# Kernel tuning notes

Hardware: AMD Instinct MI355X
Metric: run time of the kernel (lower is better)

## Reference

```python
"""Hybrid bidirectional encoder trunk (1 layer) applied to two request groups with shared weights.

Per layer: RMSNorm -> one combined input projection whose columns are partitioned into
  [MLA q-latent | MLA kv-latent | MLA shared rotary key | dilated-attention q,k,v (3 groups) |
   memory cross-attention q | 3 branch gates]
three parallel token-mixer branches (multi-head latent attention, LongNet dilated sliding-window
attention with T5 relative bias, cross-attention into 256 memory tokens), each projected to D_MODEL,
merged by per-channel sigmoid gates, one output projection, residual add; then RMSNorm -> squared-ReLU
MLP -> residual add.  Final RMSNorm.

Inputs:  x_prompt (BATCH, SEQ, D_MODEL), x_sample (DEC_BATCH, DEC_SEQ, D_MODEL),
         mem_prompt (BATCH, 256, D_MODEL), mem_sample (DEC_BATCH, 256, D_MODEL), weights.
Outputs: (y_prompt (BATCH, SEQ, D_MODEL), y_sample (DEC_BATCH, DEC_SEQ, D_MODEL)).
"""
import jax, jax.numpy as jnp
from jax import lax
import numpy as np

D_MODEL = 2048
BATCH = 2
SEQ = 8192
DEPTH = 1
DEC_BATCH = 8
DEC_SEQ = 4096

N_MEM = 256
MLA_HEADS = 12
Q_LORA = 512
KV_LORA = 512
QK_NOPE = 128
QK_ROPE = 64
V_HEAD = 128
ROPE_THETA = 10000.0
DIL_PAIRS = ((128, 1), (512, 4), (2048, 16))
DIL_GROUPS = 3
DIL_HEADS_PER_GROUP = 4
DIL_HEADS = DIL_GROUPS * DIL_HEADS_PER_GROUP
DIL_HEAD_DIM = 128
X_HEADS = 4
X_HEAD_DIM = 256
NUM_BUCKETS = 32
MAX_DISTANCE = 1024
D_FF = 4 * D_MODEL
N_BRANCH = 3
Q_BLOCK = 128
EPS = 1e-6
NEG_INF = -1e30

SPLIT_SIZES = (Q_LORA, KV_LORA, QK_ROPE, 3 * DIL_HEADS * DIL_HEAD_DIM, X_HEADS * X_HEAD_DIM, N_BRANCH * D_MODEL)
D_IN = Q_LORA + KV_LORA + QK_ROPE + 3 * DIL_HEADS * DIL_HEAD_DIM + X_HEADS * X_HEAD_DIM + N_BRANCH * D_MODEL


def rms_norm(x, g):
    x32 = x.astype(jnp.float32)
    y = x32 * lax.rsqrt(jnp.mean(x32 * x32, axis=-1, keepdims=True) + EPS)
    return (y * g.astype(jnp.float32)).astype(x.dtype)


def apply_rope(x, pos):
    half = QK_ROPE // 2
    inv = 1.0 / (ROPE_THETA ** (jnp.arange(half, dtype=jnp.float32) / half))
    ang = pos.astype(jnp.float32)[:, None] * inv[None, :]
    cos = jnp.cos(ang)[:, None, :]
    sin = jnp.sin(ang)[:, None, :]
    x32 = x.astype(jnp.float32)
    x1, x2 = x32[..., :half], x32[..., half:]
    return jnp.concatenate([x1 * cos - x2 * sin, x2 * cos + x1 * sin], axis=-1).astype(x.dtype)


def t5_bucket(rel):
    nb = NUM_BUCKETS // 2
    ret = (rel > 0).astype(np.int32) * nb
    n = np.abs(rel)
    max_exact = nb // 2
    large = max_exact + (np.log(np.maximum(n, 1) / max_exact) / np.log(MAX_DISTANCE / max_exact)
                         * (nb - max_exact)).astype(np.int32)
    large = np.minimum(large, nb - 1)
    return (ret + np.where(n < max_exact, n, large)).astype(np.int32)


def mla_attention(c_q, c_kv, k_rope, pos, g_qn, w_uq, g_kvn, w_ukv):
    B, S, _ = c_q.shape
    q = (rms_norm(c_q, g_qn) @ w_uq).reshape(B, S, MLA_HEADS, QK_NOPE + QK_ROPE)
    q = jnp.concatenate([q[..., :QK_NOPE], apply_rope(q[..., QK_NOPE:], pos)], axis=-1)
    kv = (rms_norm(c_kv, g_kvn) @ w_ukv).reshape(B, S, MLA_HEADS, QK_NOPE + V_HEAD)
    k_nope, v = kv[..., :QK_NOPE], kv[..., QK_NOPE:]
    k_pe = jnp.broadcast_to(apply_rope(k_rope[:, :, None, :], pos), (B, S, MLA_HEADS, QK_ROPE))
    k = jnp.concatenate([k_nope, k_pe], axis=-1)
    scale = (QK_NOPE + QK_ROPE) ** -0.5

    def block(q0):
        qb = lax.dynamic_slice_in_dim(q, q0, Q_BLOCK, axis=1)
        logits = jnp.einsum('bqhd,bkhd->bhqk', qb, k).astype(jnp.float32) * scale
        p = jax.nn.softmax(logits, axis=-1)
        return jnp.einsum('bhqk,bkhd->bqhd', p.astype(v.dtype), v)

    out = lax.map(block, jnp.arange(S // Q_BLOCK) * Q_BLOCK)
    return out.transpose(1, 0, 2, 3, 4).reshape(B, S, MLA_HEADS * V_HEAD)


def dilated_attention(q, k, v, rel_bias):
    B, S = q.shape[0], q.shape[1]
    scale = DIL_HEAD_DIM ** -0.5
    groups = []
    for g, (w, r) in enumerate(DIL_PAIRS):
        n_side = (w // 2) // r
        offs = np.arange(-n_side, n_side + 1, dtype=np.int32) * r
        pad = n_side * r
        kp = jnp.pad(k[:, :, g], ((0, 0), (pad, pad), (0, 0), (0, 0)))
        vp = jnp.pad(v[:, :, g], ((0, 0), (pad, pad), (0, 0), (0, 0)))
        bias = rel_bias[t5_bucket(offs)][:, g * DIL_HEADS_PER_GROUP:(g + 1) * DIL_HEADS_PER_GROUP].T
        groups.append((offs, pad, q[:, :, g], kp, vp, bias.astype(jnp.float32)))

    def block(q0):
        i = q0 + jnp.arange(Q_BLOCK)
        outs, lses = [], []
        for offs, pad, qg, kp, vp, bias in groups:
            kpos = i[:, None] + offs[None, :]
            kb = jnp.take(kp, kpos + pad, axis=1)
            vb = jnp.take(vp, kpos + pad, axis=1)
            qb = lax.dynamic_slice_in_dim(qg, q0, Q_BLOCK, axis=1)
            logits = jnp.einsum('bqhd,bqkhd->bhqk', qb, kb).astype(jnp.float32) * scale
            logits = logits + bias[None, :, None, :]
            valid = (kpos >= 0) & (kpos < S)
            logits = jnp.where(valid[None, None], logits, NEG_INF)
            m = jnp.max(logits, axis=-1, keepdims=True)
            p = jnp.exp(logits - m)
            s = jnp.sum(p, axis=-1, keepdims=True)
            outs.append(jnp.einsum('bhqk,bqkhd->bqhd', (p / s).astype(vb.dtype), vb))
            lses.append((m + jnp.log(s))[..., 0])
        alpha = jax.nn.softmax(jnp.stack(lses, axis=-1), axis=-1).transpose(0, 2, 1, 3)
        out = sum(alpha[..., gi, None].astype(outs[gi].dtype) * outs[gi] for gi in range(DIL_GROUPS))
        return out

    out = lax.map(block, jnp.arange(S // Q_BLOCK) * Q_BLOCK)
    return out.transpose(1, 0, 2, 3, 4).reshape(B, S, DIL_HEADS_PER_GROUP * DIL_HEAD_DIM)


def memory_cross_attention(q, mem_n, w_mkv):
    B, S = q.shape[0], q.shape[1]
    kv = (mem_n @ w_mkv).reshape(B, mem_n.shape[1], 2, X_HEADS, X_HEAD_DIM)
    k, v = kv[:, :, 0], kv[:, :, 1]
    logits = jnp.einsum('bshd,bmhd->bhsm', q, k).astype(jnp.float32) * (X_HEAD_DIM ** -0.5)
    p = jax.nn.softmax(logits, axis=-1)
    out = jnp.einsum('bhsm,bmhd->bshd', p.astype(v.dtype), v)
    return out.reshape(B, S, X_HEADS * X_HEAD_DIM)


def encoder_layer(x, mem, pos, rel_bias, g_attn, w_in, g_qn, w_uq, g_kvn, w_ukv, g_mem, w_mkv,
                  w_b_mla, w_b_dil, w_b_mem, w_out, g_mlp, w_up, w_down):
    B, S, _ = x.shape
    h = rms_norm(x, g_attn)
    proj = h @ w_in
    cuts = np.cumsum(SPLIT_SIZES)[:-1].tolist()
    c_q, c_kv, k_rope, dil_qkv, x_q, gate_logits = jnp.split(proj, cuts, axis=-1)

    o_mla = mla_attention(c_q, c_kv, k_rope, pos, g_qn, w_uq, g_kvn, w_ukv)
    dil = dil_qkv.reshape(B, S, 3, DIL_GROUPS, DIL_HEADS_PER_GROUP, DIL_HEAD_DIM)
    o_dil = dilated_attention(dil[:, :, 0], dil[:, :, 1], dil[:, :, 2], rel_bias)
    o_mem = memory_cross_attention(x_q.reshape(B, S, X_HEADS, X_HEAD_DIM), rms_norm(mem, g_mem), w_mkv)

    gates = jax.nn.sigmoid(gate_logits.astype(jnp.float32)).astype(x.dtype).reshape(B, S, N_BRANCH, D_MODEL)
    merged = (gates[:, :, 0] * (o_mla @ w_b_mla)
              + gates[:, :, 1] * (o_dil @ w_b_dil)
              + gates[:, :, 2] * (o_mem @ w_b_mem))
    x = x + merged @ w_out
    h = rms_norm(x, g_mlp)
    x = x + jnp.square(jax.nn.relu(h @ w_up)) @ w_down
    return x


def encoder_trunk(x, mem, rel_bias, g_attn, w_in, g_qn, w_uq, g_kvn, w_ukv, g_mem, w_mkv,
                  w_b_mla, w_b_dil, w_b_mem, w_out, g_mlp, w_up, w_down, g_final):
    pos = jnp.arange(x.shape[1])
    for l in range(DEPTH):
        x = encoder_layer(x, mem, pos, rel_bias, g_attn[l], w_in[l], g_qn[l], w_uq[l], g_kvn[l], w_ukv[l],
                          g_mem[l], w_mkv[l], w_b_mla[l], w_b_dil[l], w_b_mem[l], w_out[l],
                          g_mlp[l], w_up[l], w_down[l])
    return rms_norm(x, g_final)


def setup_inputs(seed: int = 0) -> dict:
    key = jax.random.key(seed)
    ks = jax.random.split(key, 32)
    f32 = jnp.float32

    def w(k, fan_in, shape):
        return jax.random.normal(k, shape, f32) * (fan_in ** -0.5)

    def gain(k, shape):
        return 1.0 + 0.02 * jax.random.normal(k, shape, f32)

    L = DEPTH
    return {
        "x_prompt": jax.random.normal(ks[0], (BATCH, SEQ, D_MODEL), f32),
        "x_sample": jax.random.normal(ks[1], (DEC_BATCH, DEC_SEQ, D_MODEL), f32),
        "mem_prompt": jax.random.normal(ks[2], (BATCH, N_MEM, D_MODEL), f32),
        "mem_sample": jax.random.normal(ks[3], (DEC_BATCH, N_MEM, D_MODEL), f32),
        "rel_bias": 0.5 * jax.random.normal(ks[4], (NUM_BUCKETS, DIL_HEADS), f32),
        "g_attn": gain(ks[5], (L, D_MODEL)),
        "w_in": w(ks[6], D_MODEL, (L, D_MODEL, D_IN)),
        "g_q_norm": gain(ks[7], (L, Q_LORA)),
        "w_uq": w(ks[8], Q_LORA, (L, Q_LORA, MLA_HEADS * (QK_NOPE + QK_ROPE))),
        "g_kv_norm": gain(ks[9], (L, KV_LORA)),
        "w_ukv": w(ks[10], KV_LORA, (L, KV_LORA, MLA_HEADS * (QK_NOPE + V_HEAD))),
        "g_mem": gain(ks[11], (L, D_MODEL)),
        "w_mem_kv": w(ks[12], D_MODEL, (L, D_MODEL, 2 * X_HEADS * X_HEAD_DIM)),
        "w_b_mla": w(ks[13], MLA_HEADS * V_HEAD, (L, MLA_HEADS * V_HEAD, D_MODEL)),
        "w_b_dil": w(ks[14], DIL_HEADS_PER_GROUP * DIL_HEAD_DIM, (L, DIL_HEADS_PER_GROUP * DIL_HEAD_DIM, D_MODEL)),
        "w_b_mem": w(ks[15], X_HEADS * X_HEAD_DIM, (L, X_HEADS * X_HEAD_DIM, D_MODEL)),
        "w_out": w(ks[16], D_MODEL, (L, D_MODEL, D_MODEL)),
        "g_mlp": gain(ks[17], (L, D_MODEL)),
        "w_up": w(ks[18], D_MODEL, (L, D_MODEL, D_FF)),
        "w_down": w(ks[19], D_FF, (L, D_FF, D_MODEL)),
        "g_final": gain(ks[20], (D_MODEL,)),
    }


def reference(x_prompt, x_sample, mem_prompt, mem_sample, rel_bias, g_attn, w_in, g_q_norm, w_uq,
              g_kv_norm, w_ukv, g_mem, w_mem_kv, w_b_mla, w_b_dil, w_b_mem, w_out, g_mlp, w_up, w_down,
              g_final):
    y_prompt = encoder_trunk(x_prompt, mem_prompt, rel_bias, g_attn, w_in, g_q_norm, w_uq, g_kv_norm, w_ukv,
                             g_mem, w_mem_kv, w_b_mla, w_b_dil, w_b_mem, w_out, g_mlp, w_up, w_down, g_final)
    y_sample = encoder_trunk(x_sample, mem_sample, rel_bias, g_attn, w_in, g_q_norm, w_uq, g_kv_norm, w_ukv,
                             g_mem, w_mem_kv, w_b_mla, w_b_dil, w_b_mem, w_out, g_mlp, w_up, w_down, g_final)
    return (y_prompt, y_sample)
```

## Files before the change

kernel.hip:

```cpp
#include <hip/hip_runtime.h>
#include <hip/hip_cooperative_groups.h>
#include <cstdio>
#include <cstdint>
#include <cmath>
namespace cg = cooperative_groups;
#ifndef PH
#define PH 0xffff
#endif
#ifndef DBL
#define DBL 0
#endif

#define LAS __attribute__((address_space(3)))
#define GAS __attribute__((address_space(1)))
typedef unsigned short bf16_t;
typedef short bf16x8 __attribute__((ext_vector_type(8)));
typedef short s16x4 __attribute__((ext_vector_type(4)));
typedef float f32x4 __attribute__((ext_vector_type(4)));
typedef float f32x2 __attribute__((ext_vector_type(2)));
typedef float f32x16 __attribute__((ext_vector_type(16)));
typedef unsigned u32x4 __attribute__((ext_vector_type(4)));
typedef unsigned u32x2 __attribute__((ext_vector_type(2)));

__device__ __forceinline__ float shx(float v, int lane, int mask) { return __int_as_float(__builtin_amdgcn_ds_bpermute((lane ^ mask) << 2, __float_as_int(v))); }
__device__ __forceinline__ int opaque_tid(int wv) { int l; asm volatile("v_mbcnt_lo_u32_b32 %0, -1, 0\n\tv_mbcnt_hi_u32_b32 %0, -1, %0" : "=v"(l)); return wv * 64 + l; }
constexpr int DM = 2048, MC = 8192, NCHUNK = 6, DFF = 8192;
constexpr int NPROJ = 13056;
constexpr int OFF_CQ = 0, OFF_CKV = 512, OFF_KR = 1024, OFF_DIL = 1280, OFF_XQ = 5888, OFF_GATE = 6912;
constexpr int NQ = 2304, NKV = 3072;
constexpr int NMEMROWS = 2560;
constexpr float EPS = 1e-6f;

constexpr size_t WS_CTL  = 0;
constexpr size_t WS_ROPE = 4096;
constexpr size_t WS_BIAS = WS_ROPE + (size_t)8192 * 32 * 8;
constexpr size_t WS_WIN  = WS_BIAS + 8192;
constexpr size_t WS_WUQ  = WS_WIN  + (size_t)NPROJ * 2048 * 2;
constexpr size_t WS_WUKV = WS_WUQ  + (size_t)NQ * 512 * 2;
constexpr size_t WS_WMKV = WS_WUKV + (size_t)NKV * 512 * 2;
constexpr size_t WS_WBM  = WS_WMKV + (size_t)2048 * 2048 * 2;
constexpr size_t WS_WBD  = WS_WBM  + (size_t)2048 * 1536 * 2;
constexpr size_t WS_WBX  = WS_WBD  + (size_t)2048 * 512 * 2;
constexpr size_t WS_WOUT = WS_WBX  + (size_t)2048 * 1024 * 2;
constexpr size_t WS_WUP  = WS_WOUT + (size_t)2048 * 2048 * 2;
constexpr size_t WS_WDN  = WS_WUP  + (size_t)8192 * 2048 * 2;
constexpr size_t WS_MEMN = WS_WDN  + (size_t)2048 * 8192 * 2;
constexpr size_t WS_MEMKV= WS_MEMN + (size_t)NMEMROWS * 2048 * 2;
constexpr size_t WS_H    = WS_MEMKV+ (size_t)NMEMROWS * 2048 * 2;
constexpr size_t WS_PROJ = WS_H    + (size_t)MC * 2048 * 2;
constexpr size_t WS_CQ   = WS_PROJ + (size_t)MC * NPROJ * 2;
constexpr size_t WS_CKV  = WS_CQ   + (size_t)MC * 512 * 2;
constexpr size_t WS_KPE  = WS_CKV  + (size_t)MC * 512 * 2;
constexpr size_t WS_Q    = WS_KPE  + (size_t)MC * 64 * 2;
constexpr size_t WS_KV   = WS_Q    + (size_t)MC * NQ * 2;
constexpr size_t WS_OMLA = WS_KV   + (size_t)MC * NKV * 2;
constexpr size_t WS_ODG  = WS_OMLA + (size_t)MC * 1536 * 2;
constexpr size_t WS_LSE  = WS_ODG  + (size_t)3 * MC * 512 * 4;
constexpr size_t WS_ODIL = WS_LSE  + (size_t)3 * MC * 4 * 4;
constexpr size_t WS_OMEM = WS_ODIL + (size_t)MC * 512 * 2;
constexpr size_t WS_TMP  = WS_OMEM + (size_t)MC * 1024 * 2;
constexpr size_t WS_MERG = WS_TMP  + (size_t)MC * 2048 * 4;
constexpr size_t WS_SSQ  = WS_MERG + (size_t)MC * 2048 * 2;
constexpr size_t WS_SSQ2 = WS_SSQ  + (size_t)MC * 2 * 4;
constexpr size_t WS_MLP  = WS_SSQ2 + (size_t)MC * 4;
constexpr size_t WS_MLSE = WS_MLP  + (size_t)2 * MC * 512 * 4;
constexpr size_t WS_BAR  = WS_MLSE + (size_t)2 * MC * 4 * 4;
constexpr size_t WS_END  = WS_BAR + 16384;

constexpr int LDS_BYTES = 131072 + 1024;
constexpr int LDS_BIAS_OFF = 126976;

struct Params {
    const float* in[21]; float* out; unsigned char* ws;
    float inv[32];
    unsigned char bkt[3][132];
    int pad;
};

namespace pg8 {
constexpr int BM = 256, BK = 64, HALF = 128, HTB = HALF * BK * 2, STAGE_BYTES = 8 * HTB, NXCD = 8, WGM = 8;
__host__ __device__ __forceinline__ int lds_byte(int r, int c) { const int st = (r >> 4) * 2 + (c >> 5), rr = r & 15, cc = c & 31, ob = rr * 64 + cc * 2; return st * 1024 + (ob ^ (((ob >> 9) & 1) << 5)); }
__host__ __device__ __forceinline__ void stage_rc(int b, int& R, int& C) { const int st = b / 1024, sb = b % 1024, swz = sb ^ (((sb >> 9) & 1) << 5); R = (st >> 1) * 16 + swz / 64; C = (st & 1) * 32 + (swz % 64) / 2; }
__host__ __device__ __forceinline__ int perm32(int rho) { const int n = rho >> 4, i = rho & 15; return 8 * (i >> 2) + 4 * n + (i & 3); }
struct Unit { int pm, pn; };
struct Gemm { const bf16_t* A; const bf16_t* Bt; int M, N, K, lda; };
struct StaticOrder {
    int nM, nN, nwg, G, c;
    __host__ __device__ void init(int M, int N, int G_, int c_) { nM = M / BM; nN = N / BM; nwg = nM * nN; G = G_; c = c_; }
    __host__ __device__ bool next(int i, Unit& u) const {
        const long L = (long)i * G + c; if (L >= nwg) return false;
        int wgid = (int)L; { const int q = nwg / NXCD, r = nwg % NXCD, xcd = wgid % NXCD, off = wgid / NXCD; wgid = (xcd < r ? xcd * (q + 1) : r * (q + 1) + (xcd - r) * q) + off; }
        const int nig = WGM * nN, gid = wgid / nig, fm = gid * WGM, gsz = (nM - fm) < WGM ? (nM - fm) : WGM;
        u.pm = fm + ((wgid % nig) % gsz); u.pn = (wgid % nig) / gsz; return true;
    }
};
__device__ __forceinline__ unsigned cvt_pk_bf16(float lo, float hi) { unsigned r; asm volatile("v_cvt_pk_bf16_f32 %0, %1, %2" : "=v"(r) : "v"(lo), "v"(hi)); return r; }
__device__ __forceinline__ u32x4 pack8(f32x4 v0, f32x4 v1) { u32x4 w; w.x = cvt_pk_bf16(v0[0], v0[1]); w.y = cvt_pk_bf16(v0[2], v0[3]); w.z = cvt_pk_bf16(v1[0], v1[1]); w.w = cvt_pk_bf16(v1[2], v1[3]); return w; }
__device__ __forceinline__ float bf2f(unsigned short h) { return __uint_as_float(((unsigned)h) << 16); }

__device__ __forceinline__ void st16(bf16_t* p, u32x4 v) { *(GAS u32x4*)p = v; }
__device__ __forceinline__ void stf4(float* p, f32x4 v) { *(GAS f32x4*)p = v; }
__device__ __forceinline__ f32x4 ldf4(const float* p) { return *(const GAS f32x4*)p; }
__device__ __forceinline__ float sq8(f32x4 a, f32x4 b) { return (a[0] * a[0] + a[1] * a[1]) + (a[2] * a[2] + a[3] * a[3]) + (b[0] * b[0] + b[1] * b[1]) + (b[2] * b[2] + b[3] * b[3]); }
template <int ACT  , bool RS> struct EpiStore {
    static constexpr bool PERM = true;
    bf16_t* O; int ldc; const float* rs; int rss; float invdim;
    __device__ __forceinline__ void operator()(const f32x4 (&acc)[2][2][4][2], const Unit& u, int wr, int wc, int fr, int fq) const {
        const int row0 = u.pm * BM + wr * 64 + fr, col0 = u.pn * BM + wc * 32 + 8 * fq;
#pragma unroll
        for (int ai = 0; ai < 2; ++ai)
#pragma unroll
            for (int m = 0; m < 4; ++m) { const int row = row0 + ai * HALF + m * 16; bf16_t* rowp = O + (size_t)row * ldc + col0;
                float sc = 1.f; if (RS) sc = rsqrtf(*(const GAS float*)(rs + (size_t)row * rss) * invdim + EPS);
#pragma unroll
                for (int bj = 0; bj < 2; ++bj) { f32x4 v0 = acc[ai][bj][m][0], v1 = acc[ai][bj][m][1];
                    if (RS) { v0 *= sc; v1 *= sc; }
                    if (ACT == 1) {
#pragma unroll
                        for (int e = 0; e < 4; ++e) { float a = fmaxf(v0[e], 0.f), b = fmaxf(v1[e], 0.f); v0[e] = a * a; v1[e] = b * b; } }
                    st16(rowp + bj * HALF, pack8(v0, v1)); } }
    }
};
struct EpiProj {
    static constexpr bool PERM = true;
    bf16_t* O; float* ssq; bf16_t* kpe; const f32x2* rope; int posmask;
    __device__ __forceinline__ void operator()(const f32x4 (&acc)[2][2][4][2], const Unit& u, int wr, int wc, int fr, int fq) const {
        const int row0 = u.pm * BM + wr * 64 + fr, col0 = u.pn * BM + wc * 32 + 8 * fq;
        if (u.pn == 4) {
            if (wc < 2) {
                const int p = wc * 32 + 8 * fq, j = p >> 3;
#pragma unroll
                for (int ai = 0; ai < 2; ++ai)
#pragma unroll
                    for (int m = 0; m < 4; ++m) { const int row = row0 + ai * HALF + m * 16; const int pos = row & posmask;
                        const f32x4 v0 = acc[ai][0][m][0], v1 = acc[ai][0][m][1]; f32x4 o1, o2; const f32x2* rp = rope + (size_t)pos * 32 + 4 * j;
#pragma unroll
                        for (int e = 0; e < 4; ++e) { const f32x2 cs = *(const GAS f32x2*)(rp + e); o1[e] = v0[e] * cs.x - v1[e] * cs.y; o2[e] = v1[e] * cs.x + v0[e] * cs.y; }
                        st16(kpe + (size_t)row * 64 + p, pack8(o1, o2)); }
            }
            return;
        }
#pragma unroll
        for (int ai = 0; ai < 2; ++ai)
#pragma unroll
            for (int m = 0; m < 4; ++m) { const int row = row0 + ai * HALF + m * 16; bf16_t* rowp = O + (size_t)row * NPROJ + col0;
                st16(rowp, pack8(acc[ai][0][m][0], acc[ai][0][m][1])); st16(rowp + HALF, pack8(acc[ai][1][m][0], acc[ai][1][m][1]));
                if (u.pn < 4) { float s = sq8(acc[ai][0][m][0], acc[ai][0][m][1]) + sq8(acc[ai][1][m][0], acc[ai][1][m][1]);
                    { const int ln_ = fq * 16 + fr; s += shx(s, ln_, 16); s += shx(s, ln_, 32); }
                    if (fq == 0) __hip_atomic_fetch_add(ssq + (size_t)row * 2 + (u.pn >> 1), s, __ATOMIC_RELAXED, __HIP_MEMORY_SCOPE_AGENT); } }
    }
};
struct EpiQRope {
    static constexpr bool PERM = true;
    bf16_t* Q; const f32x2* rope; int posmask; const float* ssq;
    __device__ __forceinline__ void operator()(const f32x4 (&acc)[2][2][4][2], const Unit& u, int wr, int wc, int fr, int fq) const {
        const int row0 = u.pm * BM + wr * 64 + fr, col0 = u.pn * BM + wc * 32 + 8 * fq;
#pragma unroll
        for (int ai = 0; ai < 2; ++ai)
#pragma unroll
            for (int m = 0; m < 4; ++m) { const int row = row0 + ai * HALF + m * 16; const int pos = row & posmask;
                const float sc = rsqrtf(*(const GAS float*)(ssq + (size_t)row * 2) * (1.f / 512.f) + EPS);
#pragma unroll
                for (int bj = 0; bj < 2; ++bj) { const int c = col0 + bj * HALF; const f32x4 v0 = acc[ai][bj][m][0] * sc, v1 = acc[ai][bj][m][1] * sc;
                    if (u.pn < 6) { const int h = c >> 7, d = c & 127; st16(Q + (size_t)row * NQ + h * 192 + d, pack8(v0, v1)); }
                    else { const int cc = c - 1536, h = cc >> 6, p = cc & 63, j = p >> 3; f32x4 o1, o2;
                        const f32x2* rp = rope + (size_t)pos * 32 + 4 * j;
#pragma unroll
                        for (int e = 0; e < 4; ++e) { const f32x2 cs = *(const GAS f32x2*)(rp + e); o1[e] = v0[e] * cs.x - v1[e] * cs.y; o2[e] = v1[e] * cs.x + v0[e] * cs.y; }
                        st16(Q + (size_t)row * NQ + h * 192 + 128 + p, pack8(o1, o2)); } } }
    }
};
template <int MODE  > struct EpiGate {
    static constexpr bool PERM = true;
    const bf16_t* gate; float* tmp; bf16_t* merged;
    __device__ __forceinline__ void operator()(const f32x4 (&acc)[2][2][4][2], const Unit& u, int wr, int wc, int fr, int fq) const {
        const int row0 = u.pm * BM + wr * 64 + fr, col0 = u.pn * BM + wc * 32 + 8 * fq;
#pragma unroll
        for (int ai = 0; ai < 2; ++ai)
#pragma unroll
            for (int m = 0; m < 4; ++m) { const int row = row0 + ai * HALF + m * 16;
#pragma unroll
                for (int bj = 0; bj < 2; ++bj) { const int c = col0 + bj * HALF;
                    const u32x4 gw = *(const GAS u32x4*)(gate + (size_t)row * NPROJ + c);
                    f32x4 v0 = acc[ai][bj][m][0], v1 = acc[ai][bj][m][1];
#pragma unroll
                    for (int e = 0; e < 4; ++e) {
                        const unsigned w0 = gw[e >> 1], w1 = gw[2 + (e >> 1)];
                        const float g0 = __uint_as_float((e & 1) ? (w0 & 0xffff0000u) : (w0 << 16)), g1 = __uint_as_float((e & 1) ? (w1 & 0xffff0000u) : (w1 << 16));
                        v0[e] *= 1.f / (1.f + __expf(-g0)); v1[e] *= 1.f / (1.f + __expf(-g1)); }
                    float* tp = tmp + (size_t)row * DM + c;
                    if (MODE == 0) { stf4(tp, v0); stf4(tp + 4, v1); }
                    else { v0 += ldf4(tp); v1 += ldf4(tp + 4);
                        if (MODE == 1) { stf4(tp, v0); stf4(tp + 4, v1); }
                        else st16(merged + (size_t)row * DM + c, pack8(v0, v1)); } } }
    }
};
template <bool NRM> struct EpiResid {
    static constexpr bool PERM = true;
    const float* base; float* out; bf16_t* hb; float* ssq2;
    __device__ __forceinline__ void operator()(const f32x4 (&acc)[2][2][4][2], const Unit& u, int wr, int wc, int fr, int fq) const {
        const int row0 = u.pm * BM + wr * 64 + fr, col0 = u.pn * BM + wc * 32 + 8 * fq;
#pragma unroll
        for (int ai = 0; ai < 2; ++ai)
#pragma unroll
            for (int m = 0; m < 4; ++m) { const int row = row0 + ai * HALF + m * 16; const size_t off = (size_t)row * DM + col0; float s = 0.f;
#pragma unroll
                for (int bj = 0; bj < 2; ++bj) { const f32x4 o0 = ldf4(base + off + bj * HALF) + acc[ai][bj][m][0], o1 = ldf4(base + off + bj * HALF + 4) + acc[ai][bj][m][1];
                    stf4(out + off + bj * HALF, o0); stf4(out + off + bj * HALF + 4, o1);
                    if (NRM) { st16(hb + off + bj * HALF, pack8(o0, o1)); s += sq8(o0, o1); } }
                if (NRM) { { const int ln_ = fq * 16 + fr; s += shx(s, ln_, 16); s += shx(s, ln_, 32); }
                    if (fq == 0) __hip_atomic_fetch_add(ssq2 + row, s, __ATOMIC_RELAXED, __HIP_MEMORY_SCOPE_AGENT); } }
    }
};

template <class Epi>
__device__ __forceinline__ void gemm_phase(LAS unsigned char* lds, const Gemm g, const StaticOrder& S, const Epi& E, const int wv) {
    const int tid_ = opaque_tid(wv);
    const int tid = tid_, wid = __builtin_amdgcn_readfirstlane(tid >> 6), lane = tid & 63, wr = wid >> 2, wc = wid & 3, fr = lane & 15, fq = lane >> 4;
    const int K = g.K, nt = K / BK;
    unsigned voffA[2], voffB[2];
#pragma unroll
    for (int i = 0; i < 2; ++i) { int R, C; stage_rc(tid * 16 + i * 8192, R, C); const int Rb = Epi::PERM ? ((R & ~31) + perm32(R & 31)) : R;
        voffA[i] = (unsigned)(R * g.lda + C) * 2u; voffB[i] = (unsigned)(Rb * K + C) * 2u; }
    const size_t kstep = (size_t)(BK * 2);
    const size_t hstep = (size_t)HALF * K * 2;
    const size_t tstep = 2 * hstep;
    const size_t hstepA = (size_t)HALF * g.lda * 2, tstepA = 2 * hstepA;
    const unsigned ldsw = (unsigned)wid * 1024u;
    const int aoff = lds_byte(wr * 64 + fr, fq * 8), boff = lds_byte(wc * 32 + fr, fq * 8);
#define PG8_SA(b, h) (((b) * 2 + (h)) * HTB)
#define PG8_SB(b, h) ((4 + (b) * 2 + (h)) * HTB)
#define PG8_STAGE(bufoff, gbase, voff) do { _Pragma("unroll") for (int _i = 0; _i < 2; ++_i) \
        __builtin_amdgcn_global_load_lds((const unsigned*)((const char*)(gbase) + (voff)[_i]), (LAS unsigned*)(lds + (bufoff) + ldsw + _i * 8192), 16, 0, 0); } while (0)
#define PG8_LDA(dst, b, h) do { _Pragma("unroll") for (int m = 0; m < 4; ++m) _Pragma("unroll") for (int k = 0; k < 2; ++k) dst[m][k] = *(const LAS bf16x8*)(lds + PG8_SA(b, h) + aoff + m * 2048 + k * 1024); } while (0)
#define PG8_LDB(dst, b, h) do { _Pragma("unroll") for (int n = 0; n < 2; ++n) _Pragma("unroll") for (int k = 0; k < 2; ++k) dst[n][k] = *(const LAS bf16x8*)(lds + PG8_SB(b, h) + boff + n * 2048 + k * 1024); } while (0)
#define PG8_MMA(ai, bj, At, Bt) do { __builtin_amdgcn_s_setprio(1); _Pragma("unroll") for (int m = 0; m < 4; ++m) _Pragma("unroll") for (int n = 0; n < 2; ++n) _Pragma("unroll") for (int k = 0; k < 2; ++k) \
        acc[ai][bj][m][n] = __builtin_amdgcn_mfma_f32_16x16x32_bf16(Bt[n][k], At[m][k], acc[ai][bj][m][n], 0, 0, 0); __builtin_amdgcn_s_setprio(0); } while (0)
#define PG8_WAIT_V(n) asm volatile("s_waitcnt vmcnt(" #n ")" ::: "memory")
#define PG8_WAIT_L(n) asm volatile("s_waitcnt lgkmcnt(" #n ")" ::: "memory")
#define PG8_BAR __builtin_amdgcn_s_barrier()
#define PG8_SCHED __builtin_amdgcn_sched_barrier(0)
    Unit cur, nxt; int ui = 0;
    if (!S.next(0, cur)) return;
    f32x4 acc[2][2][4][2];
#pragma unroll
    for (int a = 0; a < 2; ++a)
#pragma unroll
        for (int b = 0; b < 2; ++b)
#pragma unroll
            for (int m = 0; m < 4; ++m)
#pragma unroll
                for (int n = 0; n < 2; ++n) acc[a][b][m][n] = (f32x4){0.f, 0.f, 0.f, 0.f};
    bf16x8 At[4][2], B0[2][2], B1[2][2];
    const char* cA = (const char*)g.A + (size_t)cur.pm * tstepA; const char* cB = (const char*)g.Bt + (size_t)cur.pn * tstep;
    PG8_STAGE(PG8_SB(0, 0), cB, voffB); PG8_STAGE(PG8_SB(0, 1), cB + hstep, voffB); PG8_STAGE(PG8_SA(0, 0), cA, voffA); PG8_STAGE(PG8_SA(0, 1), cA + hstepA, voffA);
    if (wr == 1) PG8_BAR;
    PG8_WAIT_V(2); PG8_BAR;
    PG8_STAGE(PG8_SB(1, 0), cB + kstep, voffB); PG8_STAGE(PG8_SA(1, 0), cA + kstep, voffA); PG8_STAGE(PG8_SB(1, 1), cB + hstep + kstep, voffB);
    PG8_WAIT_V(6); PG8_BAR;
    for (;;) {
        const bool has_next = S.next(ui + 1, nxt);
        const char* nA = has_next ? (const char*)g.A + (size_t)nxt.pm * tstepA : cA; const char* nB = has_next ? (const char*)g.Bt + (size_t)nxt.pn * tstep : cB;
        for (int t = 0; t < nt; t += 2) {
            const bool last = (t == nt - 2);
            const char* a1 = cA + (size_t)(t + 1) * kstep;
            const char* a2 = last ? nA : cA + (size_t)(t + 2) * kstep; const char* b2 = last ? nB : cB + (size_t)(t + 2) * kstep;
            const char* a3 = a2 + kstep; const char* b3 = b2 + kstep;
            PG8_LDB(B0, 0, 0); PG8_LDB(B1, 0, 1); PG8_SCHED; PG8_LDA(At, 0, 0); PG8_STAGE(PG8_SA(1, 1), a1 + hstepA, voffA);
            PG8_WAIT_V(8); PG8_WAIT_L(0); PG8_BAR; PG8_MMA(0, 0, At, B0); PG8_MMA(0, 1, At, B1); PG8_BAR; PG8_SCHED;
            PG8_LDA(At, 0, 1); PG8_STAGE(PG8_SB(0, 0), b2, voffB); PG8_STAGE(PG8_SB(0, 1), b2 + hstep, voffB); PG8_STAGE(PG8_SA(0, 0), a2, voffA);
            PG8_WAIT_V(8); PG8_WAIT_L(0); PG8_BAR; PG8_MMA(1, 0, At, B0); PG8_MMA(1, 1, At, B1); PG8_BAR; PG8_SCHED;
            PG8_LDB(B0, 1, 0); PG8_LDB(B1, 1, 1); PG8_SCHED; PG8_LDA(At, 1, 0); PG8_STAGE(PG8_SA(0, 1), a2 + hstepA, voffA);
            PG8_WAIT_V(8); PG8_WAIT_L(0); PG8_BAR; PG8_MMA(0, 0, At, B0); PG8_MMA(0, 1, At, B1); PG8_BAR; PG8_SCHED;
            PG8_LDA(At, 1, 1); PG8_STAGE(PG8_SB(1, 0), b3, voffB); PG8_STAGE(PG8_SB(1, 1), b3 + hstep, voffB); PG8_STAGE(PG8_SA(1, 0), a3, voffA);
            PG8_WAIT_V(8); PG8_WAIT_L(0); PG8_BAR; PG8_MMA(1, 0, At, B0); PG8_MMA(1, 1, At, B1); PG8_BAR; PG8_SCHED;
        }
        if (wr == 0) PG8_BAR;
        E(acc, cur, wr, wc, fr, fq);
        if (!has_next) break;
#pragma unroll
        for (int a = 0; a < 2; ++a)
#pragma unroll
            for (int b = 0; b < 2; ++b)
#pragma unroll
                for (int m = 0; m < 4; ++m)
#pragma unroll
                    for (int n = 0; n < 2; ++n) acc[a][b][m][n] = (f32x4){0.f, 0.f, 0.f, 0.f};
        cur = nxt; cA = nA; cB = nB; ++ui;
        if (wr == 1) PG8_BAR;
    }
    PG8_WAIT_V(0);
    PG8_BAR;
#undef PG8_SA
#undef PG8_SB
#undef PG8_STAGE
#undef PG8_LDA
#undef PG8_LDB
#undef PG8_MMA
#undef PG8_WAIT_V
#undef PG8_WAIT_L
#undef PG8_BAR
#undef PG8_SCHED
}
}

namespace att {
#define KSWZ(row, colB) ((row) * 256 + ((colB) ^ (((row) & 7) << 4)))
#define XSWZ(row, colB) ((row) * 128 + ((colB) ^ ((((row) >> 1) & 7) << 4)))
#define SBAR() __builtin_amdgcn_sched_barrier(0)
__device__ __forceinline__ int crow(int r, int hi) { return (r & 3) + 8 * (r >> 2) + 4 * hi; }
__device__ __forceinline__ unsigned cvtpk(float lo, float hi) { unsigned r; asm volatile("v_cvt_pk_bf16_f32 %0, %1, %2" : "=v"(r) : "v"(lo), "v"(hi)); return r; }
__device__ __forceinline__ bf16x8 ld8(const bf16_t* p) { return *(const GAS bf16x8*)p; }

__device__ __forceinline__ void partialSM(f32x16& p0, f32x16& p1, float& m_reg, float& mn, float& alpha, const float C, const float thr) {
    float pmax = p0[0];
#pragma unroll
    for (int r = 1; r < 16; ++r) pmax = fmaxf(pmax, p0[r]);
#pragma unroll
    for (int r = 0; r < 16; ++r) pmax = fmaxf(pmax, p1[r]);
    { auto rr = __builtin_amdgcn_permlane32_swap(__float_as_uint(pmax), __float_as_uint(pmax), false, false);
      pmax = fmaxf(__uint_as_float(rr[0]), __uint_as_float(rr[1])); }
    if (__builtin_expect(__all(pmax - m_reg <= thr), 1)) { mn = m_reg; alpha = 1.f; }
    else { mn = fmaxf(m_reg, pmax); alpha = __builtin_amdgcn_exp2f((m_reg - mn) * C); m_reg = mn; }
    const float mnC = -mn * C;
#pragma unroll
    for (int r = 0; r < 16; ++r) p0[r] = fmaf(p0[r], C, mnC);
#pragma unroll
    for (int r = 0; r < 16; ++r) p1[r] = fmaf(p1[r], C, mnC);
#pragma unroll
    for (int r = 0; r < 16; ++r) p0[r] = __builtin_amdgcn_exp2f(p0[r]);
}
__device__ __forceinline__ void finishSM(f32x16& p0, f32x16& p1, float alpha, float& l_reg, bf16x8& pa0, bf16x8& pa1, bf16x8& pa2, bf16x8& pa3) {
#pragma unroll
    for (int r = 0; r < 16; ++r) p1[r] = __builtin_amdgcn_exp2f(p1[r]);
    float ps = 0;
#pragma unroll
    for (int r = 0; r < 16; ++r) ps += p0[r];
#pragma unroll
    for (int r = 0; r < 16; ++r) ps += p1[r];
    { auto rr = __builtin_amdgcn_permlane32_swap(__float_as_uint(ps), __float_as_uint(ps), false, false);
      ps = __uint_as_float(rr[0]) + __uint_as_float(rr[1]); }
    l_reg = l_reg * alpha + ps;
#define PK4(P, BASE, OUT) do { unsigned a0 = cvtpk(P[BASE + 0], P[BASE + 1]), a1 = cvtpk(P[BASE + 2], P[BASE + 3]);   \
    unsigned b0 = cvtpk(P[BASE + 4], P[BASE + 5]), b1 = cvtpk(P[BASE + 6], P[BASE + 7]);                              \
    auto r0 = __builtin_amdgcn_permlane32_swap(a0, b0, false, false); auto r1 = __builtin_amdgcn_permlane32_swap(a1, b1, false, false); \
    u32x4 w = {r0[0], r1[0], r0[1], r1[1]}; OUT = *reinterpret_cast<bf16x8*>(&w); } while (0)
    PK4(p0, 0, pa0); PK4(p0, 8, pa1); PK4(p1, 0, pa2); PK4(p1, 8, pa3);
#undef PK4
}
__device__ __forceinline__ int v_st(int k, int c) { const int kk = (k & ~0xC) | ((k & 4) << 1) | ((k & 8) >> 1); return ((kk >> 3) * 4 + (c >> 5)) * 512 + ((kk & 7) * 32 + (c & 31)) * 2; }
__device__ __forceinline__ int v_rd_base(int lane) { return ((lane & 3) << 3) | (((lane >> 2) & 3) << 6) | (((lane >> 4) & 1) << 5) | (((lane >> 5) & 1) << 8); }
constexpr int v_rd_off(int d0, int ks, int half) { return d0 * 512 + ks * 4096 + half * 2048; }
template <int OFF> __device__ __forceinline__ s16x4 tr_read(int vb) {
    s16x4 r; asm volatile("ds_read_b64_tr_b16 %0, %1 offset:%2" : "=&v"(r) : "v"(vb), "i"(OFF) : "memory"); return r;
}
template <int D0> __device__ __forceinline__ void pv_one(f32x16& od, int vb, bf16x8 pa0, bf16x8 pa1, bf16x8 pa2, bf16x8 pa3) {
    const s16x4 l0 = tr_read<v_rd_off(D0, 0, 0)>(vb), h0 = tr_read<v_rd_off(D0, 0, 1)>(vb), l1 = tr_read<v_rd_off(D0, 1, 0)>(vb), h1 = tr_read<v_rd_off(D0, 1, 1)>(vb);
    const s16x4 l2 = tr_read<v_rd_off(D0, 2, 0)>(vb), h2 = tr_read<v_rd_off(D0, 2, 1)>(vb), l3 = tr_read<v_rd_off(D0, 3, 0)>(vb), h3 = tr_read<v_rd_off(D0, 3, 1)>(vb);
    asm volatile("s_waitcnt lgkmcnt(0)" ::: "memory"); SBAR();
#define PK(L, H) (bf16x8){L[0], L[1], L[2], L[3], H[0], H[1], H[2], H[3]}
    od = __builtin_amdgcn_mfma_f32_32x32x16_bf16(pa0, PK(l0, h0), od, 0, 0, 0);
    od = __builtin_amdgcn_mfma_f32_32x32x16_bf16(pa1, PK(l1, h1), od, 0, 0, 0);
    od = __builtin_amdgcn_mfma_f32_32x32x16_bf16(pa2, PK(l2, h2), od, 0, 0, 0);
    od = __builtin_amdgcn_mfma_f32_32x32x16_bf16(pa3, PK(l3, h3), od, 0, 0, 0);
#undef PK
}
__device__ __forceinline__ void pv_d0(f32x16* o, int vb, bf16x8 pa0, bf16x8 pa1, bf16x8 pa2, bf16x8 pa3) {
    pv_one<0>(o[0], vb, pa0, pa1, pa2, pa3); pv_one<1>(o[1], vb, pa0, pa1, pa2, pa3); pv_one<2>(o[2], vb, pa0, pa1, pa2, pa3); pv_one<3>(o[3], vb, pa0, pa1, pa2, pa3);
}

template <int RX, bool HOLDX, bool DIL, bool F32OUT>
__device__ __forceinline__ void attn_unit(const bf16_t* __restrict__ Qb, long ldq,
                                          const bf16_t* __restrict__ Kh, const bf16_t* __restrict__ Vh, long ldk,
                                          const bf16_t* __restrict__ Kx, long ldkx,
                                          const int NT, const float SCALE,
                                          bf16_t* Ob, long ldo, float* Of, long ldof, float* Lse, long ldl,
                                          const int q0, const int ssub, const float* biasL, char* lds, const int wv) {
    constexpr int NX = RX / 16, NQH = 8 + (HOLDX ? NX - 1 : 0);
    constexpr int SHM_V = 64 * 128 * 2, SHM_K = 64 * 128 * 2, SHM_X = 64 * (RX ? RX : 8) * 2;
    const int tid_ = opaque_tid(wv);
    const int tid = tid_, wid = tid >> 6, lane = tid & 63, r32 = lane & 31, hi = lane >> 5;
    char* V_lds = lds; char* K_lds = lds + 2 * SHM_V; char* X_lds = lds + 2 * SHM_V + 2 * SHM_K;
    float* ws = (float*)(lds + 2 * SHM_V + 2 * SHM_K + 2 * SHM_X) + wid * 64; float* li_l = ws; float* al_l = ws + 32;
    const float C = SCALE * 1.4426950408889634f, thr = 8.f / SCALE;
    float m_reg = DIL ? -1e29f : -1e30f, l_reg = 0; f32x16 o[4] = {}; bf16x8 qr[NQH];
    const bf16_t* Qw = Qb + (long)(wid * 32 + r32) * ldq + hi * 8;
#pragma unroll
    for (int d0 = 0; d0 < NQH; ++d0) qr[d0] = ld8(Qw + d0 * 16);
    const int sr = tid >> 4, sc = (tid & 15) * 8, vst0 = v_st(sr, sc), vst1 = v_st(32 + sr, sc);
    const int xr = tid >> 3, xc = (tid & 7) * 8;
    const int vb0 = (int)(uintptr_t)V_lds + v_rd_base(lane);
    const int kbase = DIL ? q0 - 64 : 0;
    bf16x8 vs0, vs1, ks0, ks1, xs0, xs1;
#define ROWK(k) (DIL ? (long)min(max((k), 0), ssub - 1) : (long)(k))
#define SLOAD(k0) do { const long ra_ = ROWK(kbase + (k0) + sr), rb_ = ROWK(kbase + (k0) + 32 + sr); \
        vs0 = ld8(Vh + ra_ * ldk + sc); vs1 = ld8(Vh + rb_ * ldk + sc); ks0 = ld8(Kh + ra_ * ldk + sc); ks1 = ld8(Kh + rb_ * ldk + sc); \
        if constexpr (RX == 64) { xs0 = ld8(Kx + (long)((k0) + xr) * ldkx + xc); } \
        if constexpr (RX == 128) { xs0 = ld8(Kx + ra_ * ldkx + sc); xs1 = ld8(Kx + rb_ * ldkx + sc); } } while (0)
#define SWRITE(b) do { *(bf16x8*)(V_lds + (b) * SHM_V + vst0) = vs0; *(bf16x8*)(V_lds + (b) * SHM_V + vst1) = vs1; const int kc = sc * 2; \
        *(bf16x8*)(K_lds + (b) * SHM_K + KSWZ(sr, kc)) = ks0; *(bf16x8*)(K_lds + (b) * SHM_K + KSWZ(32 + sr, kc)) = ks1; \
        if constexpr (RX == 64) { *(bf16x8*)(X_lds + (b) * SHM_X + XSWZ(xr, xc * 2)) = xs0; } \
        if constexpr (RX == 128) { *(bf16x8*)(X_lds + (b) * SHM_X + KSWZ(sr, kc)) = xs0; *(bf16x8*)(X_lds + (b) * SHM_X + KSWZ(32 + sr, kc)) = xs1; } } while (0)
#define SWAIT() asm volatile("s_waitcnt vmcnt(0)" ::: "memory")
#define RESC(a) do { if (__any((a) < 1.f)) { if (hi == 0) al_l[r32] = (a); asm volatile("s_waitcnt lgkmcnt(0)" ::: "memory"); \
        _Pragma("unroll") for (int d = 0; d < 4; ++d) _Pragma("unroll") for (int r = 0; r < 16; ++r) o[d][r] *= al_l[crow(r, hi)]; } } while (0)
#define QKT(P0, P1, b) do { P0 = f32x16{}; P1 = f32x16{}; const char* Kb_ = K_lds + (b) * SHM_K; const char* Xb_ = X_lds + (b) * SHM_X; \
        _Pragma("unroll") for (int d0 = 0; d0 < 8; ++d0) { const int cb = (d0 * 16 + hi * 8) * 2; \
            const bf16x8 b0 = *reinterpret_cast<const bf16x8*>(Kb_ + KSWZ(r32, cb)); const bf16x8 b1 = *reinterpret_cast<const bf16x8*>(Kb_ + KSWZ(32 + r32, cb)); \
            P0 = __builtin_amdgcn_mfma_f32_32x32x16_bf16(b0, qr[d0], P0, 0, 0, 0); P1 = __builtin_amdgcn_mfma_f32_32x32x16_bf16(b1, qr[d0], P1, 0, 0, 0); } \
        _Pragma("unroll") for (int x = 0; x < NX; ++x) { const int cb = (x * 16 + hi * 8) * 2; bf16x8 b0, b1; \
            if constexpr (RX == 64) { b0 = *reinterpret_cast<const bf16x8*>(Xb_ + XSWZ(r32, cb)); b1 = *reinterpret_cast<const bf16x8*>(Xb_ + XSWZ(32 + r32, cb)); } \
            else { b0 = *reinterpret_cast<const bf16x8*>(Xb_ + KSWZ(r32, cb)); b1 = *reinterpret_cast<const bf16x8*>(Xb_ + KSWZ(32 + r32, cb)); } \
            bf16x8 qx; if ((8 + x) < NQH) qx = qr[(8 + x) < NQH ? (8 + x) : 0]; else qx = ld8(Qw + (8 + x) * 16); \
            P0 = __builtin_amdgcn_mfma_f32_32x32x16_bf16(b0, qx, P0, 0, 0, 0); P1 = __builtin_amdgcn_mfma_f32_32x32x16_bf16(b1, qx, P1, 0, 0, 0); } } while (0)
#define MASK(P0, P1, t) do { if constexpr (DIL) { const int qq_ = q0 + wid * 32 + r32; const int kt_ = q0 - 64 + (t) * 64 + 4 * hi; \
        _Pragma("unroll") for (int r = 0; r < 16; ++r) { const int kk_ = kt_ + (r & 3) + 8 * (r >> 2); const int rel_ = kk_ - qq_; \
            { const bool ok_ = (rel_ >= -64) & (rel_ <= 64) & (kk_ >= 0) & (kk_ < ssub); const float b_ = biasL[min(max(rel_ + 64, 0), 128)]; P0[r] = ok_ ? P0[r] + b_ : -1e30f; } \
            { const int k2_ = kk_ + 32, r2_ = rel_ + 32; const bool ok_ = (r2_ >= -64) & (r2_ <= 64) & (k2_ >= 0) & (k2_ < ssub); const float b_ = biasL[min(max(r2_ + 64, 0), 128)]; P1[r] = ok_ ? P1[r] + b_ : -1e30f; } } } } while (0)
    f32x16 pA0, pA1, pB0, pB1; float mnA, mnB, alA, alB; bf16x8 pa0, pa1, pa2, pa3;
    SLOAD(0); SWAIT(); SWRITE(0); __syncthreads();
    QKT(pA0, pA1, 0); MASK(pA0, pA1, 0); partialSM(pA0, pA1, m_reg, mnA, alA, C, thr);
    SLOAD(64);
    SWAIT(); SWRITE(1); __syncthreads();
    for (int j = 1; j + 1 < NT; j += 2) {
        SBAR(); QKT(pB0, pB1, 1); MASK(pB0, pB1, j);
        finishSM(pA0, pA1, alA, l_reg, pa0, pa1, pa2, pa3); SBAR();
        SLOAD((j + 1) * 64); SBAR();
        pv_d0(o, vb0, pa0, pa1, pa2, pa3); partialSM(pB0, pB1, m_reg, mnB, alB, C, thr);
        __syncthreads(); SWAIT(); SWRITE(0);
        RESC(alB); __syncthreads();
        SBAR(); QKT(pA0, pA1, 0); MASK(pA0, pA1, j + 1);
        finishSM(pB0, pB1, alB, l_reg, pa0, pa1, pa2, pa3); SBAR();
        SLOAD((j + 2) * 64); SBAR();
        pv_d0(o, vb0 + SHM_V, pa0, pa1, pa2, pa3); partialSM(pA0, pA1, m_reg, mnA, alA, C, thr);
        __syncthreads(); SWAIT(); SWRITE(1);
        RESC(alA); __syncthreads();
    }
    SBAR(); QKT(pB0, pB1, 1); MASK(pB0, pB1, NT - 1);
    finishSM(pA0, pA1, alA, l_reg, pa0, pa1, pa2, pa3); SBAR();
    pv_d0(o, vb0, pa0, pa1, pa2, pa3); partialSM(pB0, pB1, m_reg, mnB, alB, C, thr);
    __syncthreads(); RESC(alB);
    finishSM(pB0, pB1, alB, l_reg, pa0, pa1, pa2, pa3); SBAR();
    pv_d0(o, vb0 + SHM_V, pa0, pa1, pa2, pa3);
    if (hi == 0) li_l[r32] = l_reg; asm volatile("s_waitcnt lgkmcnt(0)" ::: "memory");
    float rli[16];
#pragma unroll
    for (int r = 0; r < 16; ++r) rli[r] = __builtin_amdgcn_rcpf(li_l[crow(r, hi)]);
    if constexpr (F32OUT) {
        float* Ow = Of + (long)(wid * 32) * ldof;
#pragma unroll
        for (int r = 0; r < 16; ++r) { const int orow = crow(r, hi);
#pragma unroll
            for (int d0 = 0; d0 < 4; ++d0) *(GAS float*)(Ow + (long)orow * ldof + d0 * 32 + r32) = o[d0][r] * rli[r]; }
        if (hi == 0) *(GAS float*)(Lse + (long)(wid * 32 + r32) * ldl) = m_reg * SCALE + __logf(l_reg);
    } else {
        bf16_t* Ow = Ob + (long)(wid * 32) * ldo;
#pragma unroll
        for (int r = 0; r < 16; ++r) { const int orow = crow(r, hi);
#pragma unroll
            for (int d0 = 0; d0 < 4; ++d0) *(GAS bf16_t*)(Ow + (long)orow * ldo + d0 * 32 + r32) = (bf16_t)(cvtpk(o[d0][r] * rli[r], 0.f) & 0xffffu); }
    }
    __syncthreads();
#undef ROWK
#undef SLOAD
#undef SWRITE
#undef SWAIT
#undef RESC
#undef QKT
#undef MASK
}
}

__device__ __forceinline__ float wave_sum(float v, int lane) {
#pragma unroll
    for (int o = 1; o < 64; o <<= 1) v += shx(v, lane, o);
    return v;
}
__device__ __forceinline__ unsigned f2bf(float f) { unsigned u = __float_as_uint(f); return (u + 0x7fffu + ((u >> 16) & 1u)) >> 16; }
__device__ __forceinline__ unsigned pk2(float lo, float hi) { return f2bf(lo) | (f2bf(hi) << 16); }
__device__ __forceinline__ float bfbits2f(unsigned h) { return __uint_as_float(h << 16); }

__device__ __forceinline__ int src_col(int mat, int n) {
    if (mat == 0) { if (n >= 1024 && n < 1088) { const int p = n - 1024, j = p >> 3, e = p & 7; return 1024 + ((e < 4) ? (4 * j + e) : (32 + 4 * j + (e - 4))); }
        return n < 1088 ? n : (n < 1280 ? -1 : n - 192); }
    if (mat == 1) { if (n < 1536) { return (n >> 7) * 192 + (n & 127); }
        const int cc = n - 1536, h = cc >> 6, p = cc & 63, j = p >> 3, e = p & 7; const int orig = (e < 4) ? (4 * j + e) : (32 + 4 * j + (e - 4)); return h * 192 + 128 + orig; }
    return n;
}
__device__ __forceinline__ void transpose_item(const float* W, int K, int Nsrc, int Ndst, bf16_t* WT, int mat, LAS float* scr, int item, int lane, const float* kscale = nullptr) {
    const int nblk = Ndst / 32, kb = item / nblk, nb = item % nblk, k0 = 64 * kb, n0 = 32 * nb;
    const int sc = src_col(mat, n0 + (lane & 31));
#pragma unroll 8
    for (int i = 0; i < 32; ++i) { const int kk = 2 * i + (lane >> 5); float wv = (sc >= 0) ? W[(size_t)(k0 + kk) * Nsrc + sc] : 0.f; if (kscale) wv *= kscale[k0 + kk]; scr[kk * 33 + (lane & 31)] = wv; }
    asm volatile("s_waitcnt lgkmcnt(0)" ::: "memory");
    const int c = lane & 7;
#pragma unroll
    for (int j = 0; j < 4; ++j) { const int n = (lane >> 3) + 8 * j; const LAS float* s = scr + (8 * c) * 33 + n;
        u32x4 o; o.x = pk2(s[0 * 33], s[1 * 33]); o.y = pk2(s[2 * 33], s[3 * 33]); o.z = pk2(s[4 * 33], s[5 * 33]); o.w = pk2(s[6 * 33], s[7 * 33]);
        *(u32x4*)(WT + (size_t)(n0 + n) * K + k0 + 8 * c) = o; }
    asm volatile("s_waitcnt lgkmcnt(0)" ::: "memory");
}
__device__ __forceinline__ void norm_row_bf16(const float* xrow, const float* g, bf16_t* orow, int lane) {
    const f32x4* xr = (const f32x4*)xrow + lane; f32x4 v[8]; float s = 0.f;
#pragma unroll
    for (int j = 0; j < 8; ++j) { v[j] = xr[64 * j]; s += (v[j].x * v[j].x + v[j].y * v[j].y) + (v[j].z * v[j].z + v[j].w * v[j].w); }
    const float rstd = rsqrtf(wave_sum(s, lane) * (1.f / 2048.f) + EPS);
    const f32x4* gr = (const f32x4*)g + lane; u32x2* o8 = (u32x2*)orow + lane;
#pragma unroll
    for (int j = 0; j < 8; ++j) { const f32x4 gg = gr[64 * j]; u32x2 w; w.x = pk2(v[j].x * rstd * gg.x, v[j].y * rstd * gg.y); w.y = pk2(v[j].z * rstd * gg.z, v[j].w * rstd * gg.w); o8[64 * j] = w; }
}
__device__ __forceinline__ void norm_row_f32(float* xrow, const float* g, int lane) {
    f32x4* xr = (f32x4*)xrow + lane; f32x4 v[8]; float s = 0.f;
#pragma unroll
    for (int j = 0; j < 8; ++j) { v[j] = xr[64 * j]; s += (v[j].x * v[j].x + v[j].y * v[j].y) + (v[j].z * v[j].z + v[j].w * v[j].w); }
    const float rstd = rsqrtf(wave_sum(s, lane) * (1.f / 2048.f) + EPS);
    const f32x4* gr = (const f32x4*)g + lane;
#pragma unroll
    for (int j = 0; j < 8; ++j) { const f32x4 gg = gr[64 * j]; xr[64 * j] = v[j] * rstd * gg; }
}


#define XB_TMO      128
#define XB_XCNT(j)  (256  + 64 * (j))
#define XB_XSUB(j)  (1280 + 64 * (j))
#define XB_XGEN(j)  (2304 + 64 * (j))
#define XB_TOP      3328
#define XB_TOPGEN   3392
#define XCD_BAR_WORDS 3456
#define XB_SPIN_CAP (1u << 18)
__device__ __forceinline__ unsigned xb_ld(unsigned* p)              { return __hip_atomic_load(p, __ATOMIC_RELAXED, __HIP_MEMORY_SCOPE_AGENT); }
__device__ __forceinline__ unsigned xb_add(unsigned* p, unsigned v) { return __hip_atomic_fetch_add(p, v, __ATOMIC_RELAXED, __HIP_MEMORY_SCOPE_AGENT); }
__device__ __forceinline__ unsigned xb_xcc_id() { return (unsigned)__builtin_amdgcn_s_getreg((3 << 11) | 20) & 0xFu; }
#define XB_SPIN(cond, bar) do { unsigned _sp = 0; while (cond) { __builtin_amdgcn_s_sleep(1); \
    if ((++_sp & 255u) == 0u) { if (xb_ld(&(bar)[XB_TMO])) break; if (_sp > XB_SPIN_CAP) { atomicAdd(&(bar)[XB_TMO], 1u); break; } } } } while (0)
struct XcdBarrier { unsigned* bar; unsigned x; volatile LAS unsigned* st; };
__device__ __forceinline__ void xcd_barrier_complete(unsigned* bar, unsigned x, unsigned& nloc, unsigned& nx) {
    const unsigned G = gridDim.x * gridDim.y * gridDim.z;
    unsigned sum, cnt, mine, sp = 0u;
    for (;;) {
        sum = 0u; cnt = 0u; mine = 0u;
#pragma unroll
        for (unsigned j = 0; j < 16; ++j) { const unsigned c = xb_ld(&bar[XB_XCNT(j)]); sum += c; cnt += (c > 0u) ? 1u : 0u; mine = (j == x) ? c : mine; }
        if (sum == G) break;
        __builtin_amdgcn_s_sleep(1);
        if ((++sp & 255u) == 0u) { if (xb_ld(&bar[XB_TMO])) break; if (sp > XB_SPIN_CAP) { atomicAdd(&bar[XB_TMO], 1u); break; } }
    }
    nloc = mine > 0u ? mine : 1u; nx = cnt > 0u ? cnt : 1u;
}
__device__ __forceinline__ void xcd_barrier(const XcdBarrier& b, const bool leader_thread) {
    asm volatile("s_waitcnt vmcnt(0)" ::: "memory");
    __syncthreads();
    if (leader_thread) {
        unsigned* bar = b.bar;
        __builtin_amdgcn_s_waitcnt(0);
        unsigned nloc = b.st[0], nx = b.st[1];
        if (nloc == 0u) { xcd_barrier_complete(bar, b.x, nloc, nx); b.st[0] = nloc; b.st[1] = nx; }
        const unsigned old = xb_add(&bar[XB_XSUB(b.x)], 1u);
        const unsigned gen = old / nloc;
        if (old + 1u == (gen + 1u) * nloc) {
            __builtin_amdgcn_fence(__ATOMIC_RELEASE, "agent");
            asm volatile("s_waitcnt vmcnt(0)" ::: "memory");
            const unsigned og = xb_add(&bar[XB_TOP], 1u);
            const unsigned tg = og / nx;
            if (og + 1u == (tg + 1u) * nx) xb_add(&bar[XB_TOPGEN], 1u);
            else XB_SPIN(xb_ld(&bar[XB_TOPGEN]) == tg, bar);
            __builtin_amdgcn_fence(__ATOMIC_ACQUIRE, "agent");
            xb_add(&bar[XB_XGEN(b.x)], 1u);
            asm volatile("s_waitcnt vmcnt(0)" ::: "memory");
        } else {
            XB_SPIN(xb_ld(&bar[XB_XGEN(b.x)]) == gen, bar);
            __builtin_amdgcn_fence(__ATOMIC_ACQUIRE, "agent");
            asm volatile("s_waitcnt vmcnt(0)" ::: "memory");
        }
    }
    __syncthreads();
}

__global__ void __launch_bounds__(512, 2) fwd_megakernel(Params P) {
    extern __shared__ __attribute__((aligned(16))) unsigned char lds[];
    cg::grid_group grid = cg::this_grid();
    const int G = gridDim.x, bx = blockIdx.x, NGW = G * 8;
    const int wv_s = __builtin_amdgcn_readfirstlane((int)threadIdx.x >> 6);
    XcdBarrier xbar;
    {   volatile LAS unsigned* st = (volatile LAS unsigned*)((LAS unsigned char*)lds + 131072);
        if (threadIdx.x < 2) st[threadIdx.x] = 0u;
        __syncthreads();
        xbar.bar = (unsigned*)(P.ws + WS_BAR); xbar.x = xb_xcc_id(); xbar.st = st;
        if (threadIdx.x == 0) (void)xb_add(&xbar.bar[XB_XCNT(xbar.x)], 1u); }
#define GSYNC() xcd_barrier(xbar, opaque_tid(wv_s) == 0)
#define OPQ() const int tid_ = opaque_tid(wv_s); const int tid = tid_, lane = tid & 63, wave = __builtin_amdgcn_readfirstlane(tid >> 6), gw = bx * 8 + wave; (void)tid; (void)lane; (void)gw; WSP()
    LAS unsigned char* ldsl = (LAS unsigned char*)lds;
#define WSP() unsigned char* ws = P.ws; asm volatile("" : "+s"(ws))
#define ROPE ((const f32x2*)(ws + WS_ROPE))
#define BIAS ((float*)(ws + WS_BIAS))
#define WIN ((bf16_t*)(ws + WS_WIN))
#define WUQ ((bf16_t*)(ws + WS_WUQ))
#define WUKV ((bf16_t*)(ws + WS_WUKV))
#define WMKV ((bf16_t*)(ws + WS_WMKV))
#define WBM ((bf16_t*)(ws + WS_WBM))
#define WBD ((bf16_t*)(ws + WS_WBD))
#define WBX ((bf16_t*)(ws + WS_WBX))
#define WOUT ((bf16_t*)(ws + WS_WOUT))
#define WUP ((bf16_t*)(ws + WS_WUP))
#define WDN ((bf16_t*)(ws + WS_WDN))
#define MEMN ((bf16_t*)(ws + WS_MEMN))
#define MEMKV ((bf16_t*)(ws + WS_MEMKV))
#define H ((bf16_t*)(ws + WS_H))
#define PROJ ((bf16_t*)(ws + WS_PROJ))
#define UPACT ((bf16_t*)(ws + WS_PROJ))
#define CQ ((bf16_t*)(ws + WS_CQ))
#define CKV ((bf16_t*)(ws + WS_CKV))
#define KPE ((bf16_t*)(ws + WS_KPE))
#define QB ((bf16_t*)(ws + WS_Q))
#define KVB ((bf16_t*)(ws + WS_KV))
#define OMLA ((bf16_t*)(ws + WS_OMLA))
#define ODG ((float*)(ws + WS_ODG))
#define LSEB ((float*)(ws + WS_LSE))
#define ODIL ((bf16_t*)(ws + WS_ODIL))
#define OMEM ((bf16_t*)(ws + WS_OMEM))
#define TMP ((float*)(ws + WS_TMP))
#define MERG ((bf16_t*)(ws + WS_MERG))
#define SSQ ((float*)(ws + WS_SSQ))
#define SSQ2 ((float*)(ws + WS_SSQ2))
#define MLP ((float*)(ws + WS_MLP))
#define MLSE ((float*)(ws + WS_MLSE))

    {
        OPQ();
        LAS float* scr = (LAS float*)(ldsl + wave * 16384);
        constexpr int I0 = 32 * (NPROJ / 32), I1 = 8 * (NQ / 32), I2 = 8 * (NKV / 32), I3 = 32 * 64, I4 = 24 * 64, I5 = 8 * 64, I6 = 16 * 64, I7 = 32 * 64, I8 = 32 * 256, I9 = 128 * 64;
        constexpr int NITEMS = I0 + I1 + I2 + I3 + I4 + I5 + I6 + I7 + I8 + I9;
        for (int it = gw; it < NITEMS; it += NGW) {
            int r = it;
            if (r < I0) { transpose_item(P.in[6], 2048, 12864, NPROJ, WIN, 0, scr, r, lane); continue; } r -= I0;
            if (r < I1) { transpose_item(P.in[8], 512, NQ, NQ, WUQ, 1, scr, r, lane, P.in[7]); continue; } r -= I1;
            if (r < I2) { transpose_item(P.in[10], 512, NKV, NKV, WUKV, 2, scr, r, lane, P.in[9]); continue; } r -= I2;
            if (r < I3) { transpose_item(P.in[12], 2048, 2048, 2048, WMKV, 2, scr, r, lane); continue; } r -= I3;
            if (r < I4) { transpose_item(P.in[13], 1536, 2048, 2048, WBM, 2, scr, r, lane); continue; } r -= I4;
            if (r < I5) { transpose_item(P.in[14], 512, 2048, 2048, WBD, 2, scr, r, lane); continue; } r -= I5;
            if (r < I6) { transpose_item(P.in[15], 1024, 2048, 2048, WBX, 2, scr, r, lane); continue; } r -= I6;
            if (r < I7) { transpose_item(P.in[16], 2048, 2048, 2048, WOUT, 2, scr, r, lane); continue; } r -= I7;
            if (r < I8) { transpose_item(P.in[18], 2048, 8192, 8192, WUP, 2, scr, r, lane, P.in[17]); continue; } r -= I8;
            transpose_item(P.in[19], 8192, 2048, 2048, WDN, 2, scr, r, lane);
        }
        for (int idx = bx * 512 + tid; idx < 8192 * 32; idx += G * 512) {
            const int pos = idx >> 5, i = idx & 31; const float ang = (float)pos * P.inv[i];
            float t = ang * 0.15915494309189535f; t = t - floorf(t);
            const float rr = (t > 0.5f ? t - 1.f : t) * 6.283185307179586f;
            ((f32x2*)(ws + WS_ROPE))[idx] = (f32x2){__cosf(rr), __sinf(rr)};
        }
        for (int idx = bx * 512 + tid; idx < 12 * 129; idx += G * 512) {
            const int gh = idx / 129, k = idx % 129, g = gh >> 2;
            BIAS[idx] = P.in[4][(int)P.bkt[g][k] * 12 + gh] * 11.313708498984761f;
        }
        for (int m = gw; m < NMEMROWS; m += NGW) {
            const float* src = (m < 512) ? P.in[2] + (size_t)m * DM : P.in[3] + (size_t)(m - 512) * DM;
            norm_row_bf16(src, P.in[11], MEMN + (size_t)m * DM, lane);
        }
    }
    grid.sync();

    for (int ch = 0; ch < NCHUNK; ++ch) {
        const float* xin = (ch < 2) ? P.in[0] + (size_t)ch * MC * DM : P.in[1] + (size_t)(ch - 2) * MC * DM;
        float* xout = P.out + (size_t)ch * MC * DM;
        const int S = (ch < 2) ? 8192 : 4096;
        { OPQ(); for (int m = gw; m < MC; m += NGW) { norm_row_bf16(xin + (size_t)m * DM, P.in[5], H + (size_t)m * DM, lane);
            if (lane < 2) SSQ[m * 2 + lane] = 0.f; if (lane == 2) SSQ2[m] = 0.f; } }
        GSYNC();
        if ((PH & 8) && ch == 0) { WSP(); pg8::Gemm g{MEMN, WMKV, NMEMROWS, 2048, 2048, 2048}; pg8::StaticOrder So; So.init(NMEMROWS, 2048, G, G - 1 - bx);
            pg8::EpiStore<0, false> E{MEMKV, 2048, nullptr, 0, 0.f}; pg8::gemm_phase(ldsl, g, So, E, wv_s); }
        if (PH & 8) { WSP(); pg8::Gemm g{H, WIN, MC, NPROJ, 2048, 2048}; pg8::StaticOrder So; So.init(MC, NPROJ, G, bx);
          pg8::EpiProj E{PROJ, SSQ, KPE, ROPE, S - 1}; pg8::gemm_phase(ldsl, g, So, E, wv_s); }
        GSYNC();
        if (PH & 16) { WSP(); pg8::Gemm g{PROJ + OFF_CQ, WUQ, MC, NQ, 512, NPROJ}; pg8::StaticOrder So; So.init(MC, NQ, G, bx);
          pg8::EpiQRope E{QB, ROPE, S - 1, SSQ}; pg8::gemm_phase(ldsl, g, So, E, wv_s); }
        if (PH & 32) { WSP(); pg8::Gemm g{PROJ + OFF_CKV, WUKV, MC, NKV, 512, NPROJ}; pg8::StaticOrder So; So.init(MC, NKV, G, (bx + 128) % G);
          pg8::EpiStore<0, true> E{KVB, NKV, SSQ + 1, 2, 1.f / 512.f}; pg8::gemm_phase(ldsl, g, So, E, wv_s); }
        GSYNC();
        for (int rep_ = 0; rep_ < ((DBL & 1) ? 2 : 1); ++rep_)
        for (int u = bx; u < 1152; u += G) {
            OPQ();
            if ((PH & 1) && u < 256) {
                const int h = u >> 5, qb = u & 31, rowq = qb * 256, seqbase = (rowq / S) * S;
                att::attn_unit<64, true, false, false>(QB + (size_t)rowq * NQ + h * 192, NQ, KVB + (size_t)seqbase * NKV + h * 256, KVB + (size_t)seqbase * NKV + h * 256 + 128, NKV,
                    KPE + (size_t)seqbase * 64, 64, S / 64, 0.07216878364870322f, OMLA + (size_t)rowq * 1536 + h * 128, 1536, nullptr, 0, nullptr, 0, 0, 0, nullptr, (char*)lds, wv_s);
            } else if ((PH & 1) && u >= 256 && u < 512) {
                const int v = u - 256, half = v & 1, w = v >> 1, h4 = w >> 5, h = 8 + h4, qb = w & 31, rowq = qb * 256, seqbase = (rowq / S) * S, kr0 = seqbase + half * (S / 2);
                att::attn_unit<64, true, false, true>(QB + (size_t)rowq * NQ + h * 192, NQ, KVB + (size_t)kr0 * NKV + h * 256, KVB + (size_t)kr0 * NKV + h * 256 + 128, NKV,
                    KPE + (size_t)kr0 * 64, 64, S / 128, 0.07216878364870322f, nullptr, 0, MLP + ((size_t)half * MC + rowq) * 512 + h4 * 128, 512,
                    MLSE + ((size_t)half * MC + rowq) * 4 + h4, 4, 0, 0, nullptr, (char*)lds, wv_s);
            } else if ((PH & 2) && u >= 512 && u < 896) {
                const int v = u - 512, g = v >> 7, w = v & 127, hh = w >> 5, x = w & 31;
                const int per = S / 256, sq = x / per, y = x % per, r = (g == 0) ? 1 : (g == 1 ? 4 : 16), nblk = per / r, c = y / nblk, qb = y % nblk;
                const int seqbase = sq * S, ssub = S / r, q0 = qb * 256;
                float* bl = (float*)(lds + LDS_BIAS_OFF);
                if (tid < 129) bl[tid] = BIAS[(g * 4 + hh) * 129 + tid];
                __syncthreads();
                const size_t tok0 = (size_t)seqbase + c;
                const bf16_t* kb = PROJ + tok0 * NPROJ + OFF_DIL + 1536 + g * 512 + hh * 128;
                att::attn_unit<0, false, true, true>(PROJ + (tok0 + (size_t)r * q0) * NPROJ + OFF_DIL + g * 512 + hh * 128, (long)r * NPROJ, kb, kb + 1536, (long)r * NPROJ,
                    nullptr, 0, 6, 0.08838834764831845f, nullptr, 0, ODG + ((size_t)g * MC + tok0 + (size_t)r * q0) * 512 + hh * 128, (long)r * 512,
                    LSEB + ((size_t)g * MC + tok0 + (size_t)r * q0) * 4 + hh, (long)r * 4, q0, ssub, bl, (char*)lds, wv_s);
            } else if ((PH & 4) && u >= 896) {
                const int v = u - 896, vh = v & 1, w = v >> 1, h = w >> 5, qb = w & 31, rowq = qb * 256;
                const int bg = (ch < 2) ? ch : 2 + (ch - 2) * 2 + rowq / 4096;
                const bf16_t* kb = MEMKV + (size_t)bg * 256 * 2048 + h * 256;
                att::attn_unit<128, false, false, false>(PROJ + (size_t)rowq * NPROJ + OFF_XQ + h * 256, NPROJ, kb, kb + 1024 + vh * 128, 2048, kb + 128, 2048, 4, 0.0625f,
                    OMEM + (size_t)rowq * 1024 + h * 256 + vh * 128, 1024, nullptr, 0, nullptr, 0, 0, 0, nullptr, (char*)lds, wv_s);
            }
        }
        GSYNC();
        { OPQ();
        for (int m = gw; m < MC; m += NGW) {
            const int hh = lane >> 4; float l[3], wgt[3];
#pragma unroll
            for (int g = 0; g < 3; ++g) l[g] = LSEB[((size_t)g * MC + m) * 4 + hh];
            const float mx = fmaxf(l[0], fmaxf(l[1], l[2])); float sum = 0.f;
#pragma unroll
            for (int g = 0; g < 3; ++g) { wgt[g] = __expf(l[g] - mx); sum += wgt[g]; }
            const float inv = 1.f / sum; f32x4 a0 = {0.f, 0.f, 0.f, 0.f}, a1 = {0.f, 0.f, 0.f, 0.f};
#pragma unroll
            for (int g = 0; g < 3; ++g) { const f32x4* op = (const f32x4*)(ODG + ((size_t)g * MC + m) * 512) + 2 * lane; a0 += op[0] * (wgt[g] * inv); a1 += op[1] * (wgt[g] * inv); }
            u32x4 o; o.x = pk2(a0.x, a0.y); o.y = pk2(a0.z, a0.w); o.z = pk2(a1.x, a1.y); o.w = pk2(a1.z, a1.w);
            *((u32x4*)(ODIL + (size_t)m * 512) + lane) = o;
            {
                const float l0 = MLSE[((size_t)0 * MC + m) * 4 + hh], l1 = MLSE[((size_t)1 * MC + m) * 4 + hh]; const float mx2 = fmaxf(l0, l1);
                const float w0 = __expf(l0 - mx2), w1 = __expf(l1 - mx2), iv = 1.f / (w0 + w1);
                const f32x4* p0 = (const f32x4*)(MLP + ((size_t)0 * MC + m) * 512) + 2 * lane; const f32x4* p1 = (const f32x4*)(MLP + ((size_t)1 * MC + m) * 512) + 2 * lane;
                const f32x4 b0 = p0[0] * (w0 * iv) + p1[0] * (w1 * iv), b1 = p0[1] * (w0 * iv) + p1[1] * (w1 * iv);
                u32x4 o2; o2.x = pk2(b0.x, b0.y); o2.y = pk2(b0.z, b0.w); o2.z = pk2(b1.x, b1.y); o2.w = pk2(b1.z, b1.w);
                *((u32x4*)(OMLA + (size_t)m * 1536 + 1024) + lane) = o2; }
        } }
        if (PH & 64) { WSP(); pg8::Gemm g{OMLA, WBM, MC, 2048, 1536, 1536}; pg8::StaticOrder So; So.init(MC, 2048, G, bx);
          pg8::EpiGate<0> E{PROJ + OFF_GATE, TMP, MERG}; pg8::gemm_phase(ldsl, g, So, E, wv_s); }
        GSYNC();
        if (PH & 128) { WSP(); pg8::Gemm g{ODIL, WBD, MC, 2048, 512, 512}; pg8::StaticOrder So; So.init(MC, 2048, G, bx);
          pg8::EpiGate<1> E{PROJ + OFF_GATE + 2048, TMP, MERG}; pg8::gemm_phase(ldsl, g, So, E, wv_s); }
        if (PH & 256) { WSP(); pg8::Gemm g{OMEM, WBX, MC, 2048, 1024, 1024}; pg8::StaticOrder So; So.init(MC, 2048, G, bx);
          pg8::EpiGate<2> E{PROJ + OFF_GATE + 4096, TMP, MERG}; pg8::gemm_phase(ldsl, g, So, E, wv_s); }
        GSYNC();
        if (PH & 512) { WSP(); pg8::Gemm g{MERG, WOUT, MC, 2048, 2048, 2048}; pg8::StaticOrder So; So.init(MC, 2048, G, bx);
          pg8::EpiResid<true> E{xin, xout, H, SSQ2}; pg8::gemm_phase(ldsl, g, So, E, wv_s); }
        GSYNC();
        for (int rep_ = 0; rep_ < ((DBL & 2) ? 2 : 1); ++rep_)
        if (PH & 1024) { WSP(); pg8::Gemm g{H, WUP, MC, DFF, 2048, 2048}; pg8::StaticOrder So; So.init(MC, DFF, G, bx);
          pg8::EpiStore<1, true> E{UPACT, DFF, SSQ2, 1, 1.f / 2048.f}; pg8::gemm_phase(ldsl, g, So, E, wv_s); }
        GSYNC();
        if (PH & 2048) { WSP(); pg8::Gemm g{UPACT, WDN, MC, 2048, DFF, DFF}; pg8::StaticOrder So; So.init(MC, 2048, G, bx);
          pg8::EpiResid<false> E{xout, xout, nullptr, nullptr}; pg8::gemm_phase(ldsl, g, So, E, wv_s); }
        GSYNC();
        { OPQ(); for (int m = gw; m < MC; m += NGW) norm_row_f32(xout + (size_t)m * DM, P.in[20], lane); }
    }
}

static int t5_bucket_host(int rel) {
    const int nb = 16; int ret = (rel > 0) ? nb : 0; const int n = rel < 0 ? -rel : rel; const int max_exact = nb / 2;
    int large = max_exact + (int)(std::log((double)(n > 1 ? n : 1) / max_exact) / std::log(1024.0 / max_exact) * (nb - max_exact));
    if (large > nb - 1) large = nb - 1;
    return ret + (n < max_exact ? n : large);
}
extern "C" void kernel_launch(void* const* d_in, const int* in_sizes, int n_in, void* d_out, int out_size, void* d_ws, size_t ws_size, hipStream_t stream) {
    static int grid = 0;
    if (grid == 0) {
        if (n_in != 21 || ws_size < WS_END) { fprintf(stderr, "kernel_launch: n_in %d ws %zu (need %zu)\n", n_in, ws_size, (size_t)WS_END); grid = -1; return; }
        int dev = 0, cus = 0, per_cu = 0;
        hipGetDevice(&dev); hipDeviceGetAttribute(&cus, hipDeviceAttributeMultiprocessorCount, dev);
        hipFuncSetAttribute((const void*)fwd_megakernel, hipFuncAttributeMaxDynamicSharedMemorySize, LDS_BYTES);
        hipOccupancyMaxActiveBlocksPerMultiprocessor(&per_cu, (const void*)fwd_megakernel, 512, LDS_BYTES);
        if (per_cu < 1) per_cu = 1;
        grid = cus * 1;
        (void)hipGetLastError();
    }
    if (grid < 0) return;
    Params p{};
    for (int i = 0; i < 21; ++i) p.in[i] = (const float*)d_in[i];
    p.out = (float*)d_out; p.ws = (unsigned char*)d_ws;
    for (int i = 0; i < 32; ++i) p.inv[i] = 1.0f / powf(10000.0f, (float)i / 32.0f);
    const int dil[3] = {1, 4, 16};
    for (int g = 0; g < 3; ++g) for (int k = 0; k < 129; ++k) p.bkt[g][k] = (unsigned char)t5_bucket_host((k - 64) * dil[g]);
    (void)hipMemsetAsync((char*)d_ws + WS_BAR, 0, 16384, stream);
    void* args[] = {&p};
    hipError_t e = hipLaunchCooperativeKernel((const void*)fwd_megakernel, dim3(grid), dim3(512), args, LDS_BYTES, stream);
    if (e != hipSuccess) fprintf(stderr, "cooperative launch failed: %s (grid %d)\n", hipGetErrorString(e), grid);
}
```

Before: 10.46 ms.

## Fuse branch projections into one concatenated GEMM and fuse final RMSNorm into down-proj

The three branch output projections (MLA, dilated, memory) become a single K=3072 GEMM over a concatenated activation buffer and weight. Per-branch sigmoid gating is applied in-loop through an accumulator-rescaling hook, replacing the separate float TMP accumulation passes. The final RMSNorm is fused into the down-projection epilogue using atomics and a per-row-block spin counter. The next chunk's input RMSNorm is prefetched by idle workgroups during the input projection, and some attention unit orderings are changed. These remove grid syncs and intermediate memory passes, at the cost of spin-wait risk and extra transcendental work in the gate hook.

```diff
diff --git a/kernel.hip b/kernel.hip
--- a/kernel.hip
+++ b/kernel.hip
@@ -54,7 +54,7 @@
 constexpr size_t WS_Q    = WS_KPE  + (size_t)MC * 64 * 2;
 constexpr size_t WS_KV   = WS_Q    + (size_t)MC * NQ * 2;
 constexpr size_t WS_OMLA = WS_KV   + (size_t)MC * NKV * 2;
-constexpr size_t WS_ODG  = WS_OMLA + (size_t)MC * 1536 * 2;
+constexpr size_t WS_ODG  = WS_OMLA + (size_t)MC * 3072 * 2;
 constexpr size_t WS_LSE  = WS_ODG  + (size_t)3 * MC * 512 * 4;
 constexpr size_t WS_ODIL = WS_LSE  + (size_t)3 * MC * 4 * 4;
 constexpr size_t WS_OMEM = WS_ODIL + (size_t)MC * 512 * 2;
@@ -64,7 +64,11 @@
 constexpr size_t WS_SSQ2 = WS_SSQ  + (size_t)MC * 2 * 4;
 constexpr size_t WS_MLP  = WS_SSQ2 + (size_t)MC * 4;
 constexpr size_t WS_MLSE = WS_MLP  + (size_t)2 * MC * 512 * 4;
-constexpr size_t WS_BAR  = WS_MLSE + (size_t)2 * MC * 4 * 4;
+constexpr size_t WS_HN1  = WS_MLSE + (size_t)2 * MC * 4 * 4;
+constexpr size_t WS_HX   = WS_HN1  + (size_t)MC * 2048 * 2;
+constexpr size_t WS_SSQ3 = WS_HX   + (size_t)MC * 2048 * 2;
+constexpr size_t WS_PCNT = WS_SSQ3 + (size_t)MC * 4;
+constexpr size_t WS_BAR  = WS_PCNT + 32 * 64 * 4;
 constexpr size_t WS_END  = WS_BAR + 16384;
 
 constexpr int LDS_BYTES = 131072 + 1024;
@@ -103,7 +107,7 @@
 __device__ __forceinline__ f32x4 ldf4(const float* p) { return *(const GAS f32x4*)p; }
 __device__ __forceinline__ float sq8(f32x4 a, f32x4 b) { return (a[0] * a[0] + a[1] * a[1]) + (a[2] * a[2] + a[3] * a[3]) + (b[0] * b[0] + b[1] * b[1]) + (b[2] * b[2] + b[3] * b[3]); }
 template <int ACT  , bool RS> struct EpiStore {
-    static constexpr bool PERM = true;
+    static constexpr bool PERM = true, HOOK = false;
     bf16_t* O; int ldc; const float* rs; int rss; float invdim;
     __device__ __forceinline__ void operator()(const f32x4 (&acc)[2][2][4][2], const Unit& u, int wr, int wc, int fr, int fq) const {
         const int row0 = u.pm * BM + wr * 64 + fr, col0 = u.pn * BM + wc * 32 + 8 * fq;
@@ -122,7 +126,7 @@
     }
 };
 struct EpiProj {
-    static constexpr bool PERM = true;
+    static constexpr bool PERM = true, HOOK = false;
     bf16_t* O; float* ssq; bf16_t* kpe; const f32x2* rope; int posmask;
     __device__ __forceinline__ void operator()(const f32x4 (&acc)[2][2][4][2], const Unit& u, int wr, int wc, int fr, int fq) const {
         const int row0 = u.pm * BM + wr * 64 + fr, col0 = u.pn * BM + wc * 32 + 8 * fq;
@@ -151,7 +155,7 @@
     }
 };
 struct EpiQRope {
-    static constexpr bool PERM = true;
+    static constexpr bool PERM = true, HOOK = false;
     bf16_t* Q; const f32x2* rope; int posmask; const float* ssq;
     __device__ __forceinline__ void operator()(const f32x4 (&acc)[2][2][4][2], const Unit& u, int wr, int wc, int fr, int fq) const {
         const int row0 = u.pm * BM + wr * 64 + fr, col0 = u.pn * BM + wc * 32 + 8 * fq;
@@ -171,7 +175,7 @@
     }
 };
 template <int MODE  > struct EpiGate {
-    static constexpr bool PERM = true;
+    static constexpr bool PERM = true, HOOK = false;
     const bf16_t* gate; float* tmp; bf16_t* merged;
     __device__ __forceinline__ void operator()(const f32x4 (&acc)[2][2][4][2], const Unit& u, int wr, int wc, int fr, int fq) const {
         const int row0 = u.pm * BM + wr * 64 + fr, col0 = u.pn * BM + wc * 32 + 8 * fq;
@@ -195,8 +199,40 @@
                         else st16(merged + (size_t)row * DM + c, pack8(v0, v1)); } } }
     }
 };
+struct EpiBranch {
+    static constexpr bool PERM = true, HOOK = true;
+    const bf16_t* gate; bf16_t* merged;
+    static __device__ __forceinline__ float gsel(const u32x4& w, int i) { const unsigned x = w[i >> 1]; return __uint_as_float((i & 1) ? (x & 0xffff0000u) : (x << 16)); }
+    __device__ __forceinline__ void hook(f32x4 (&acc)[2][2][4][2], const Unit& u, int seg, int wr, int wc, int fr, int fq) const {
+        const int row0 = u.pm * BM + wr * 64 + fr, col0 = u.pn * BM + wc * 32 + 8 * fq;
+        int zero = 0;
+#pragma unroll
+        for (int ai = 0; ai < 2; ++ai)
+#pragma unroll
+            for (int m = 0; m < 4; ++m) { const bf16_t* gp = gate + (size_t)(row0 + ai * HALF + m * 16 + zero) * NPROJ + seg * 2048 + col0;
+#pragma unroll
+                for (int bj = 0; bj < 2; ++bj) { const u32x4 ga = *(const GAS u32x4*)(gp + bj * HALF), gb = *(const GAS u32x4*)(gp + 2048 + bj * HALF);
+#pragma unroll
+                    for (int e = 0; e < 4; ++e) {
+                        acc[ai][bj][m][0][e] *= (1.f + __expf(-gsel(gb, e))) * __builtin_amdgcn_rcpf(1.f + __expf(-gsel(ga, e)));
+                        acc[ai][bj][m][1][e] *= (1.f + __expf(-gsel(gb, 4 + e))) * __builtin_amdgcn_rcpf(1.f + __expf(-gsel(ga, 4 + e))); } }
+                asm volatile("" : "+v"(zero), "+v"(acc[ai][0][m][0]), "+v"(acc[ai][1][m][1])); }
+    }
+    __device__ __forceinline__ void operator()(const f32x4 (&acc)[2][2][4][2], const Unit& u, int wr, int wc, int fr, int fq) const {
+        const int row0 = u.pm * BM + wr * 64 + fr, col0 = u.pn * BM + wc * 32 + 8 * fq;
+#pragma unroll
+        for (int ai = 0; ai < 2; ++ai)
+#pragma unroll
+            for (int m = 0; m < 4; ++m) { const int row = row0 + ai * HALF + m * 16; const bf16_t* gp = gate + (size_t)row * NPROJ + 4096 + col0;
+#pragma unroll
+                for (int bj = 0; bj < 2; ++bj) { const u32x4 gw = *(const GAS u32x4*)(gp + bj * HALF); f32x4 v0 = acc[ai][bj][m][0], v1 = acc[ai][bj][m][1];
+#pragma unroll
+                    for (int e = 0; e < 4; ++e) { v0[e] *= __builtin_amdgcn_rcpf(1.f + __expf(-gsel(gw, e))); v1[e] *= __builtin_amdgcn_rcpf(1.f + __expf(-gsel(gw, 4 + e))); }
+                    st16(merged + (size_t)row * DM + col0 + bj * HALF, pack8(v0, v1)); } }
+    }
+};
 template <bool NRM> struct EpiResid {
-    static constexpr bool PERM = true;
+    static constexpr bool PERM = true, HOOK = false;
     const float* base; float* out; bf16_t* hb; float* ssq2;
     __device__ __forceinline__ void operator()(const f32x4 (&acc)[2][2][4][2], const Unit& u, int wr, int wc, int fr, int fq) const {
         const int row0 = u.pm * BM + wr * 64 + fr, col0 = u.pn * BM + wc * 32 + 8 * fq;
@@ -210,6 +246,37 @@
                     if (NRM) { st16(hb + off + bj * HALF, pack8(o0, o1)); s += sq8(o0, o1); } }
                 if (NRM) { { const int ln_ = fq * 16 + fr; s += shx(s, ln_, 16); s += shx(s, ln_, 32); }
                     if (fq == 0) __hip_atomic_fetch_add(ssq2 + row, s, __ATOMIC_RELAXED, __HIP_MEMORY_SCOPE_AGENT); } }
+    }
+};
+
+struct EpiFinal {
+    static constexpr bool PERM = true, HOOK = false;
+    const float* base; float* out; const float* gfin; float* ssq3; unsigned* pcnt;
+    __device__ __forceinline__ void operator()(f32x4 (&acc)[2][2][4][2], const Unit& u, int wr, int wc, int fr, int fq) const {
+        const int row0 = u.pm * BM + wr * 64 + fr, col0 = u.pn * BM + wc * 32 + 8 * fq; const int ln_ = fq * 16 + fr;
+#pragma unroll
+        for (int ai = 0; ai < 2; ++ai)
+#pragma unroll
+            for (int m = 0; m < 4; ++m) { const int row = row0 + ai * HALF + m * 16; const size_t off = (size_t)row * DM + col0; float s = 0.f;
+#pragma unroll
+                for (int bj = 0; bj < 2; ++bj) { acc[ai][bj][m][0] += ldf4(base + off + bj * HALF); acc[ai][bj][m][1] += ldf4(base + off + bj * HALF + 4); s += sq8(acc[ai][bj][m][0], acc[ai][bj][m][1]); }
+                s += shx(s, ln_, 16); s += shx(s, ln_, 32);
+                if (fq == 0) __hip_atomic_fetch_add(ssq3 + row, s, __ATOMIC_RELAXED, __HIP_MEMORY_SCOPE_AGENT); }
+        asm volatile("s_waitcnt vmcnt(0)" ::: "memory");
+        unsigned* cw = pcnt + 64 * u.pm;
+        if (ln_ == 0) __hip_atomic_fetch_add(cw, 1u, __ATOMIC_RELAXED, __HIP_MEMORY_SCOPE_AGENT);
+        { unsigned sp = 0; while ((unsigned)__builtin_amdgcn_readfirstlane(__hip_atomic_load(cw, __ATOMIC_RELAXED, __HIP_MEMORY_SCOPE_AGENT)) < 64u) { __builtin_amdgcn_s_sleep(2); if (++sp > (1u << 22)) break; } }
+        __builtin_amdgcn_fence(__ATOMIC_ACQUIRE, "agent");
+        f32x4 g0[2], g1[2];
+#pragma unroll
+        for (int bj = 0; bj < 2; ++bj) { g0[bj] = ldf4(gfin + col0 + bj * HALF); g1[bj] = ldf4(gfin + col0 + bj * HALF + 4); }
+#pragma unroll
+        for (int ai = 0; ai < 2; ++ai)
+#pragma unroll
+            for (int m = 0; m < 4; ++m) { const int row = row0 + ai * HALF + m * 16; const size_t off = (size_t)row * DM + col0;
+                const float rstd = rsqrtf(__hip_atomic_load(ssq3 + row, __ATOMIC_RELAXED, __HIP_MEMORY_SCOPE_AGENT) * (1.f / 2048.f) + EPS);
+#pragma unroll
+                for (int bj = 0; bj < 2; ++bj) { stf4(out + off + bj * HALF, acc[ai][bj][m][0] * rstd * g0[bj]); stf4(out + off + bj * HALF + 4, acc[ai][bj][m][1] * rstd * g1[bj]); } }
     }
 };
 
@@ -261,19 +328,28 @@
     for (;;) {
         const bool has_next = S.next(ui + 1, nxt);
         const char* nA = has_next ? (const char*)g.A + (size_t)nxt.pm * tstepA : cA; const char* nB = has_next ? (const char*)g.Bt + (size_t)nxt.pn * tstep : cB;
-        for (int t = 0; t < nt; t += 2) {
-            const bool last = (t == nt - 2);
-            const char* a1 = cA + (size_t)(t + 1) * kstep;
-            const char* a2 = last ? nA : cA + (size_t)(t + 2) * kstep; const char* b2 = last ? nB : cB + (size_t)(t + 2) * kstep;
-            const char* a3 = a2 + kstep; const char* b3 = b2 + kstep;
-            PG8_LDB(B0, 0, 0); PG8_LDB(B1, 0, 1); PG8_SCHED; PG8_LDA(At, 0, 0); PG8_STAGE(PG8_SA(1, 1), a1 + hstepA, voffA);
-            PG8_WAIT_V(8); PG8_WAIT_L(0); PG8_BAR; PG8_MMA(0, 0, At, B0); PG8_MMA(0, 1, At, B1); PG8_BAR; PG8_SCHED;
-            PG8_LDA(At, 0, 1); PG8_STAGE(PG8_SB(0, 0), b2, voffB); PG8_STAGE(PG8_SB(0, 1), b2 + hstep, voffB); PG8_STAGE(PG8_SA(0, 0), a2, voffA);
-            PG8_WAIT_V(8); PG8_WAIT_L(0); PG8_BAR; PG8_MMA(1, 0, At, B0); PG8_MMA(1, 1, At, B1); PG8_BAR; PG8_SCHED;
-            PG8_LDB(B0, 1, 0); PG8_LDB(B1, 1, 1); PG8_SCHED; PG8_LDA(At, 1, 0); PG8_STAGE(PG8_SA(0, 1), a2 + hstepA, voffA);
-            PG8_WAIT_V(8); PG8_WAIT_L(0); PG8_BAR; PG8_MMA(0, 0, At, B0); PG8_MMA(0, 1, At, B1); PG8_BAR; PG8_SCHED;
-            PG8_LDA(At, 1, 1); PG8_STAGE(PG8_SB(1, 0), b3, voffB); PG8_STAGE(PG8_SB(1, 1), b3 + hstep, voffB); PG8_STAGE(PG8_SA(1, 0), a3, voffA);
-            PG8_WAIT_V(8); PG8_WAIT_L(0); PG8_BAR; PG8_MMA(1, 0, At, B0); PG8_MMA(1, 1, At, B1); PG8_BAR; PG8_SCHED;
+#define PG8_KITER(t) do { \
+            const bool last = (t == nt - 2); \
+            const char* a1 = cA + (size_t)(t + 1) * kstep; \
+            const char* a2 = last ? nA : cA + (size_t)(t + 2) * kstep; const char* b2 = last ? nB : cB + (size_t)(t + 2) * kstep; \
+            const char* a3 = a2 + kstep; const char* b3 = b2 + kstep; \
+            PG8_LDB(B0, 0, 0); PG8_LDB(B1, 0, 1); PG8_SCHED; PG8_LDA(At, 0, 0); PG8_STAGE(PG8_SA(1, 1), a1 + hstepA, voffA); \
+            PG8_WAIT_V(8); PG8_WAIT_L(0); PG8_BAR; PG8_MMA(0, 0, At, B0); PG8_MMA(0, 1, At, B1); PG8_BAR; PG8_SCHED; \
+            PG8_LDA(At, 0, 1); PG8_STAGE(PG8_SB(0, 0), b2, voffB); PG8_STAGE(PG8_SB(0, 1), b2 + hstep, voffB); PG8_STAGE(PG8_SA(0, 0), a2, voffA); \
+            PG8_WAIT_V(8); PG8_WAIT_L(0); PG8_BAR; PG8_MMA(1, 0, At, B0); PG8_MMA(1, 1, At, B1); PG8_BAR; PG8_SCHED; \
+            PG8_LDB(B0, 1, 0); PG8_LDB(B1, 1, 1); PG8_SCHED; PG8_LDA(At, 1, 0); PG8_STAGE(PG8_SA(0, 1), a2 + hstepA, voffA); \
+            PG8_WAIT_V(8); PG8_WAIT_L(0); PG8_BAR; PG8_MMA(0, 0, At, B0); PG8_MMA(0, 1, At, B1); PG8_BAR; PG8_SCHED; \
+            PG8_LDA(At, 1, 1); PG8_STAGE(PG8_SB(1, 0), b3, voffB); PG8_STAGE(PG8_SB(1, 1), b3 + hstep, voffB); PG8_STAGE(PG8_SA(1, 0), a3, voffA); \
+            PG8_WAIT_V(8); PG8_WAIT_L(0); PG8_BAR; PG8_MMA(1, 0, At, B0); PG8_MMA(1, 1, At, B1); PG8_BAR; PG8_SCHED; \
+        } while (0)
+        if constexpr (Epi::HOOK) {
+            int t = 0;
+#pragma nounroll
+            for (int seg = 0; seg < 3; ++seg) { const int te = (seg == 0) ? 24 : (seg == 1 ? 32 : nt);
+                for (; t < te; t += 2) PG8_KITER(t);
+                if (seg < 2) E.hook(acc, cur, seg, wr, wc, fr, fq); }
+        } else {
+            for (int t = 0; t < nt; t += 2) PG8_KITER(t);
         }
         if (wr == 0) PG8_BAR;
         E(acc, cur, wr, wc, fr, fq);
@@ -301,6 +377,7 @@
 #undef PG8_WAIT_L
 #undef PG8_BAR
 #undef PG8_SCHED
+#undef PG8_KITER
 }
 }
 
@@ -376,7 +453,7 @@
                                           const int NT, const float SCALE,
                                           bf16_t* Ob, long ldo, float* Of, long ldof, float* Lse, long ldl,
                                           const int q0, const int ssub, const float* biasL, char* lds, const int wv) {
-    constexpr int NX = RX / 16, NQH = 8 + (HOLDX ? NX - 1 : 0);
+    constexpr int NX = RX / 16, NQH = 8 + (HOLDX ? NX : 0);
     constexpr int SHM_V = 64 * 128 * 2, SHM_K = 64 * 128 * 2, SHM_X = 64 * (RX ? RX : 8) * 2;
     const int tid_ = opaque_tid(wv);
     const int tid = tid_, wid = tid >> 6, lane = tid & 63, r32 = lane & 31, hi = lane >> 5;
@@ -487,7 +564,8 @@
         const int cc = n - 1536, h = cc >> 6, p = cc & 63, j = p >> 3, e = p & 7; const int orig = (e < 4) ? (4 * j + e) : (32 + 4 * j + (e - 4)); return h * 192 + 128 + orig; }
     return n;
 }
-__device__ __forceinline__ void transpose_item(const float* W, int K, int Nsrc, int Ndst, bf16_t* WT, int mat, LAS float* scr, int item, int lane, const float* kscale = nullptr) {
+__device__ __forceinline__ void transpose_item(const float* W, int K, int Nsrc, int Ndst, bf16_t* WT, int mat, LAS float* scr, int item, int lane, const float* kscale = nullptr, int ldw = 0, int koff = 0) {
+    if (ldw == 0) ldw = K;
     const int nblk = Ndst / 32, kb = item / nblk, nb = item % nblk, k0 = 64 * kb, n0 = 32 * nb;
     const int sc = src_col(mat, n0 + (lane & 31));
 #pragma unroll 8
@@ -497,7 +575,7 @@
 #pragma unroll
     for (int j = 0; j < 4; ++j) { const int n = (lane >> 3) + 8 * j; const LAS float* s = scr + (8 * c) * 33 + n;
         u32x4 o; o.x = pk2(s[0 * 33], s[1 * 33]); o.y = pk2(s[2 * 33], s[3 * 33]); o.z = pk2(s[4 * 33], s[5 * 33]); o.w = pk2(s[6 * 33], s[7 * 33]);
-        *(u32x4*)(WT + (size_t)(n0 + n) * K + k0 + 8 * c) = o; }
+        *(u32x4*)(WT + (size_t)(n0 + n) * ldw + koff + k0 + 8 * c) = o; }
     asm volatile("s_waitcnt lgkmcnt(0)" ::: "memory");
 }
 __device__ __forceinline__ void norm_row_bf16(const float* xrow, const float* g, bf16_t* orow, int lane) {
@@ -597,7 +675,7 @@
 #define WUQ ((bf16_t*)(ws + WS_WUQ))
 #define WUKV ((bf16_t*)(ws + WS_WUKV))
 #define WMKV ((bf16_t*)(ws + WS_WMKV))
-#define WBM ((bf16_t*)(ws + WS_WBM))
+#define WBCAT ((bf16_t*)(ws + WS_WBM))
 #define WBD ((bf16_t*)(ws + WS_WBD))
 #define WBX ((bf16_t*)(ws + WS_WBX))
 #define WOUT ((bf16_t*)(ws + WS_WOUT))
@@ -613,7 +691,7 @@
 #define KPE ((bf16_t*)(ws + WS_KPE))
 #define QB ((bf16_t*)(ws + WS_Q))
 #define KVB ((bf16_t*)(ws + WS_KV))
-#define OMLA ((bf16_t*)(ws + WS_OMLA))
+#define OCAT ((bf16_t*)(ws + WS_OMLA))
 #define ODG ((float*)(ws + WS_ODG))
 #define LSEB ((float*)(ws + WS_LSE))
 #define ODIL ((bf16_t*)(ws + WS_ODIL))
@@ -624,6 +702,10 @@
 #define SSQ2 ((float*)(ws + WS_SSQ2))
 #define MLP ((float*)(ws + WS_MLP))
 #define MLSE ((float*)(ws + WS_MLSE))
+#define HN1 ((bf16_t*)(ws + WS_HN1))
+#define HX ((bf16_t*)(ws + WS_HX))
+#define SSQ3 ((float*)(ws + WS_SSQ3))
+#define PCNT ((unsigned*)(ws + WS_PCNT))
 
     {
         OPQ();
@@ -636,9 +718,9 @@
             if (r < I1) { transpose_item(P.in[8], 512, NQ, NQ, WUQ, 1, scr, r, lane, P.in[7]); continue; } r -= I1;
             if (r < I2) { transpose_item(P.in[10], 512, NKV, NKV, WUKV, 2, scr, r, lane, P.in[9]); continue; } r -= I2;
             if (r < I3) { transpose_item(P.in[12], 2048, 2048, 2048, WMKV, 2, scr, r, lane); continue; } r -= I3;
-            if (r < I4) { transpose_item(P.in[13], 1536, 2048, 2048, WBM, 2, scr, r, lane); continue; } r -= I4;
-            if (r < I5) { transpose_item(P.in[14], 512, 2048, 2048, WBD, 2, scr, r, lane); continue; } r -= I5;
-            if (r < I6) { transpose_item(P.in[15], 1024, 2048, 2048, WBX, 2, scr, r, lane); continue; } r -= I6;
+            if (r < I4) { transpose_item(P.in[13], 1536, 2048, 2048, WBCAT, 2, scr, r, lane, nullptr, 3072, 0); continue; } r -= I4;
+            if (r < I5) { transpose_item(P.in[14], 512, 2048, 2048, WBCAT, 2, scr, r, lane, nullptr, 3072, 1536); continue; } r -= I5;
+            if (r < I6) { transpose_item(P.in[15], 1024, 2048, 2048, WBCAT, 2, scr, r, lane, nullptr, 3072, 2048); continue; } r -= I6;
             if (r < I7) { transpose_item(P.in[16], 2048, 2048, 2048, WOUT, 2, scr, r, lane); continue; } r -= I7;
             if (r < I8) { transpose_item(P.in[18], 2048, 8192, 8192, WUP, 2, scr, r, lane, P.in[17]); continue; } r -= I8;
             transpose_item(P.in[19], 8192, 2048, 2048, WDN, 2, scr, r, lane);
@@ -653,6 +735,7 @@
             const int gh = idx / 129, k = idx % 129, g = gh >> 2;
             BIAS[idx] = P.in[4][(int)P.bkt[g][k] * 12 + gh] * 11.313708498984761f;
         }
+        for (int m = gw; m < MC; m += NGW) { norm_row_bf16(P.in[0] + (size_t)m * DM, P.in[5], H + (size_t)m * DM, lane); if (lane < 2) SSQ[m * 2 + lane] = 0.f; }
         for (int m = gw; m < NMEMROWS; m += NGW) {
             const float* src = (m < 512) ? P.in[2] + (size_t)m * DM : P.in[3] + (size_t)(m - 512) * DM;
             norm_row_bf16(src, P.in[11], MEMN + (size_t)m * DM, lane);
@@ -664,13 +747,18 @@
         const float* xin = (ch < 2) ? P.in[0] + (size_t)ch * MC * DM : P.in[1] + (size_t)(ch - 2) * MC * DM;
         float* xout = P.out + (size_t)ch * MC * DM;
         const int S = (ch < 2) ? 8192 : 4096;
-        { OPQ(); for (int m = gw; m < MC; m += NGW) { norm_row_bf16(xin + (size_t)m * DM, P.in[5], H + (size_t)m * DM, lane);
-            if (lane < 2) SSQ[m * 2 + lane] = 0.f; if (lane == 2) SSQ2[m] = 0.f; } }
-        GSYNC();
         if ((PH & 8) && ch == 0) { WSP(); pg8::Gemm g{MEMN, WMKV, NMEMROWS, 2048, 2048, 2048}; pg8::StaticOrder So; So.init(NMEMROWS, 2048, G, G - 1 - bx);
             pg8::EpiStore<0, false> E{MEMKV, 2048, nullptr, 0, 0.f}; pg8::gemm_phase(ldsl, g, So, E, wv_s); }
-        if (PH & 8) { WSP(); pg8::Gemm g{H, WIN, MC, NPROJ, 2048, 2048}; pg8::StaticOrder So; So.init(MC, NPROJ, G, bx);
+        if (PH & 8) { WSP(); pg8::Gemm g{(ch & 1) ? HN1 : H, WIN, MC, NPROJ, 2048, 2048}; pg8::StaticOrder So; So.init(MC, NPROJ, G, bx);
           pg8::EpiProj E{PROJ, SSQ, KPE, ROPE, S - 1}; pg8::gemm_phase(ldsl, g, So, E, wv_s); }
+        if (ch + 1 < NCHUNK) {
+            const int nfull = (MC / 256) * (NPROJ / 256) - 6 * G, nfill = G - nfull;
+            if (nfull >= 0 && nfill > 0 && bx >= nfull) { OPQ();
+                const float* xn = (ch + 1 < 2) ? P.in[0] + (size_t)(ch + 1) * MC * DM : P.in[1] + (size_t)(ch - 1) * MC * DM; bf16_t* hn = ((ch + 1) & 1) ? HN1 : H;
+                for (int m = (bx - nfull) * 8 + wave; m < MC; m += nfill * 8) norm_row_bf16(xn + (size_t)m * DM, P.in[5], hn + (size_t)m * DM, lane); }
+            else if (nfull < 0 || nfill <= 0) { OPQ();
+                const float* xn = (ch + 1 < 2) ? P.in[0] + (size_t)(ch + 1) * MC * DM : P.in[1] + (size_t)(ch - 1) * MC * DM; bf16_t* hn = ((ch + 1) & 1) ? HN1 : H;
+                for (int m = gw; m < MC; m += NGW) norm_row_bf16(xn + (size_t)m * DM, P.in[5], hn + (size_t)m * DM, lane); } }
         GSYNC();
         if (PH & 16) { WSP(); pg8::Gemm g{PROJ + OFF_CQ, WUQ, MC, NQ, 512, NPROJ}; pg8::StaticOrder So; So.init(MC, NQ, G, bx);
           pg8::EpiQRope E{QB, ROPE, S - 1, SSQ}; pg8::gemm_phase(ldsl, g, So, E, wv_s); }
@@ -681,11 +769,11 @@
         for (int u = bx; u < 1152; u += G) {
             OPQ();
             if ((PH & 1) && u < 256) {
-                const int h = u >> 5, qb = u & 31, rowq = qb * 256, seqbase = (rowq / S) * S;
+                const int h = u & 7, qb = u >> 3, rowq = qb * 256, seqbase = (rowq / S) * S;
                 att::attn_unit<64, true, false, false>(QB + (size_t)rowq * NQ + h * 192, NQ, KVB + (size_t)seqbase * NKV + h * 256, KVB + (size_t)seqbase * NKV + h * 256 + 128, NKV,
-                    KPE + (size_t)seqbase * 64, 64, S / 64, 0.07216878364870322f, OMLA + (size_t)rowq * 1536 + h * 128, 1536, nullptr, 0, nullptr, 0, 0, 0, nullptr, (char*)lds, wv_s);
+                    KPE + (size_t)seqbase * 64, 64, S / 64, 0.07216878364870322f, OCAT + (size_t)rowq * 3072 + h * 128, 3072, nullptr, 0, nullptr, 0, 0, 0, nullptr, (char*)lds, wv_s);
             } else if ((PH & 1) && u >= 256 && u < 512) {
-                const int v = u - 256, half = v & 1, w = v >> 1, h4 = w >> 5, h = 8 + h4, qb = w & 31, rowq = qb * 256, seqbase = (rowq / S) * S, kr0 = seqbase + half * (S / 2);
+                const int v = u - 256, half = v & 1, h4 = (v & 7) >> 1, h = 8 + h4, qb = v >> 3, rowq = qb * 256, seqbase = (rowq / S) * S, kr0 = seqbase + half * (S / 2);
                 att::attn_unit<64, true, false, true>(QB + (size_t)rowq * NQ + h * 192, NQ, KVB + (size_t)kr0 * NKV + h * 256, KVB + (size_t)kr0 * NKV + h * 256 + 128, NKV,
                     KPE + (size_t)kr0 * 64, 64, S / 128, 0.07216878364870322f, nullptr, 0, MLP + ((size_t)half * MC + rowq) * 512 + h4 * 128, 512,
                     MLSE + ((size_t)half * MC + rowq) * 4 + h4, 4, 0, 0, nullptr, (char*)lds, wv_s);
@@ -706,13 +794,14 @@
                 const int bg = (ch < 2) ? ch : 2 + (ch - 2) * 2 + rowq / 4096;
                 const bf16_t* kb = MEMKV + (size_t)bg * 256 * 2048 + h * 256;
                 att::attn_unit<128, false, false, false>(PROJ + (size_t)rowq * NPROJ + OFF_XQ + h * 256, NPROJ, kb, kb + 1024 + vh * 128, 2048, kb + 128, 2048, 4, 0.0625f,
-                    OMEM + (size_t)rowq * 1024 + h * 256 + vh * 128, 1024, nullptr, 0, nullptr, 0, 0, 0, nullptr, (char*)lds, wv_s);
+                    OCAT + (size_t)rowq * 3072 + 2048 + h * 256 + vh * 128, 3072, nullptr, 0, nullptr, 0, 0, 0, nullptr, (char*)lds, wv_s);
             }
         }
         GSYNC();
         { OPQ();
         for (int m = gw; m < MC; m += NGW) {
             const int hh = lane >> 4; float l[3], wgt[3];
+            if (lane < 2) SSQ[m * 2 + lane] = 0.f; if (lane == 2) SSQ2[m] = 0.f; if (lane == 3) SSQ3[m] = 0.f; if (lane == 4 && m < 32) PCNT[64 * m] = 0u;
 #pragma unroll
             for (int g = 0; g < 3; ++g) l[g] = LSEB[((size_t)g * MC + m) * 4 + hh];
             const float mx = fmaxf(l[0], fmaxf(l[1], l[2])); float sum = 0.f;
@@ -722,34 +811,37 @@
 #pragma unroll
             for (int g = 0; g < 3; ++g) { const f32x4* op = (const f32x4*)(ODG + ((size_t)g * MC + m) * 512) + 2 * lane; a0 += op[0] * (wgt[g] * inv); a1 += op[1] * (wgt[g] * inv); }
             u32x4 o; o.x = pk2(a0.x, a0.y); o.y = pk2(a0.z, a0.w); o.z = pk2(a1.x, a1.y); o.w = pk2(a1.z, a1.w);
-            *((u32x4*)(ODIL + (size_t)m * 512) + lane) = o;
+            *((u32x4*)(OCAT + (size_t)m * 3072 + 1536) + lane) = o;
             {
                 const float l0 = MLSE[((size_t)0 * MC + m) * 4 + hh], l1 = MLSE[((size_t)1 * MC + m) * 4 + hh]; const float mx2 = fmaxf(l0, l1);
                 const float w0 = __expf(l0 - mx2), w1 = __expf(l1 - mx2), iv = 1.f / (w0 + w1);
                 const f32x4* p0 = (const f32x4*)(MLP + ((size_t)0 * MC + m) * 512) + 2 * lane; const f32x4* p1 = (const f32x4*)(MLP + ((size_t)1 * MC + m) * 512) + 2 * lane;
                 const f32x4 b0 = p0[0] * (w0 * iv) + p1[0] * (w1 * iv), b1 = p0[1] * (w0 * iv) + p1[1] * (w1 * iv);
                 u32x4 o2; o2.x = pk2(b0.x, b0.y); o2.y = pk2(b0.z, b0.w); o2.z = pk2(b1.x, b1.y); o2.w = pk2(b1.z, b1.w);
-                *((u32x4*)(OMLA + (size_t)m * 1536 + 1024) + lane) = o2; }
+                *((u32x4*)(OCAT + (size_t)m * 3072 + 1024) + lane) = o2; }
         } }
-        if (PH & 64) { WSP(); pg8::Gemm g{OMLA, WBM, MC, 2048, 1536, 1536}; pg8::StaticOrder So; So.init(MC, 2048, G, bx);
-          pg8::EpiGate<0> E{PROJ + OFF_GATE, TMP, MERG}; pg8::gemm_phase(ldsl, g, So, E, wv_s); }
         GSYNC();
-        if (PH & 128) { WSP(); pg8::Gemm g{ODIL, WBD, MC, 2048, 512, 512}; pg8::StaticOrder So; So.init(MC, 2048, G, bx);
-          pg8::EpiGate<1> E{PROJ + OFF_GATE + 2048, TMP, MERG}; pg8::gemm_phase(ldsl, g, So, E, wv_s); }
-        if (PH & 256) { WSP(); pg8::Gemm g{OMEM, WBX, MC, 2048, 1024, 1024}; pg8::StaticOrder So; So.init(MC, 2048, G, bx);
-          pg8::EpiGate<2> E{PROJ + OFF_GATE + 4096, TMP, MERG}; pg8::gemm_phase(ldsl, g, So, E, wv_s); }
+        if (PH & 64) { WSP(); pg8::Gemm g{OCAT, WBCAT, MC, 2048, 3072, 3072}; pg8::StaticOrder So; So.init(MC, 2048, G, bx);
+          pg8::EpiBranch E{PROJ + OFF_GATE, MERG}; pg8::gemm_phase(ldsl, g, So, E, wv_s); }
         GSYNC();
         if (PH & 512) { WSP(); pg8::Gemm g{MERG, WOUT, MC, 2048, 2048, 2048}; pg8::StaticOrder So; So.init(MC, 2048, G, bx);
-          pg8::EpiResid<true> E{xin, xout, H, SSQ2}; pg8::gemm_phase(ldsl, g, So, E, wv_s); }
+          pg8::EpiResid<true> E{xin, xout, HX, SSQ2}; pg8::gemm_phase(ldsl, g, So, E, wv_s); }
         GSYNC();
         for (int rep_ = 0; rep_ < ((DBL & 2) ? 2 : 1); ++rep_)
-        if (PH & 1024) { WSP(); pg8::Gemm g{H, WUP, MC, DFF, 2048, 2048}; pg8::StaticOrder So; So.init(MC, DFF, G, bx);
+        if (PH & 1024) { WSP(); pg8::Gemm g{HX, WUP, MC, DFF, 2048, 2048}; pg8::StaticOrder So; So.init(MC, DFF, G, bx);
           pg8::EpiStore<1, true> E{UPACT, DFF, SSQ2, 1, 1.f / 2048.f}; pg8::gemm_phase(ldsl, g, So, E, wv_s); }
         GSYNC();
-        if (PH & 2048) { WSP(); pg8::Gemm g{UPACT, WDN, MC, 2048, DFF, DFF}; pg8::StaticOrder So; So.init(MC, 2048, G, bx);
-          pg8::EpiResid<false> E{xout, xout, nullptr, nullptr}; pg8::gemm_phase(ldsl, g, So, E, wv_s); }
-        GSYNC();
-        { OPQ(); for (int m = gw; m < MC; m += NGW) norm_row_f32(xout + (size_t)m * DM, P.in[20], lane); }
+        if (G == 256) {
+            WSP(); pg8::Gemm g{UPACT, WDN, MC, 2048, DFF, DFF}; pg8::StaticOrder So; So.init(MC, 2048, G, bx);
+            pg8::EpiFinal E{xout, xout, P.in[20], SSQ3, PCNT}; pg8::gemm_phase(ldsl, g, So, E, wv_s);
+            GSYNC();
+        } else {
+            { WSP(); pg8::Gemm g{UPACT, WDN, MC, 2048, DFF, DFF}; pg8::StaticOrder So; So.init(MC, 2048, G, bx);
+              pg8::EpiResid<false> E{xout, xout, nullptr, nullptr}; pg8::gemm_phase(ldsl, g, So, E, wv_s); }
+            GSYNC();
+            { OPQ(); for (int m = gw; m < MC; m += NGW) norm_row_f32(xout + (size_t)m * DM, P.in[20], lane); }
+            GSYNC();
+        }
     }
 }
 
```

New measurement: 10.15 ms. -3.0%, faster.
